# Performance work log

Hardware: AMD Instinct MI355X
Metric: run time of the kernel (lower is better)

## Reference

```python
"""Hybrid bidirectional encoder trunk: DEPTH post-norm (DeepNorm) residual layers.

Each layer:
  token mixing (parallel head groups, Hymba-style): ONE combined input projection of
  the normalised residual stream, columns partitioned into
    - attention head group: GQA (8 query heads, 2 kv heads, head_dim 128) with per-head
      RMS-normalised q/k and 2-D axial rotary positions (row = t // GRID_W, col = t % GRID_W),
      bidirectional, swept in 128-query blocks;
    - Hyena head group (order 2): width-3 centred short conv on [x0, x1, v], implicit
      per-channel two-sided long filters (FFN over sinusoidal position features times an
      exponential-decay window, separate forward / backward filters and decays), applied
      by one FFT convolution with zero padding to 2L, gated y = x0 * conv(x1 * v);
  each group output is RMS-normalised with its own gain, groups concatenated, ONE output
  projection; x <- LayerNorm(alpha * x + mix).
  channel mixing: gated MLP with a centred width-3 depthwise conv on the gate branch
  between the up-projection and GELU; x <- LayerNorm(alpha * x + ffn).

Input  x: (BATCH, SEQ, D_MODEL) float32.  Output: (BATCH, SEQ, D_MODEL).
"""
import math
import jax, jax.numpy as jnp
from jax import lax

D_MODEL = 2048
BATCH = 1
SEQ = 8192
DEPTH = 2

D_MIX = D_MODEL
ATT_WIDTH = D_MIX // 2
HYENA_WIDTH = D_MIX - ATT_WIDTH
HEAD_DIM = 128
N_Q_HEADS = ATT_WIDTH // HEAD_DIM
N_KV_HEADS = 2
GQA_GROUP = N_Q_HEADS // N_KV_HEADS
KV_WIDTH = N_KV_HEADS * HEAD_DIM
FILTER_EMB = 33
FILTER_HIDDEN = 64
DECAY_TARGET = 1e-2
FAST_DECAY_PCT = 0.3
SLOW_DECAY_PCT = 1.5
D_FF = 5504
GRID_W = 64
Q_BLOCK = 128
ROPE_THETA = 10000.0
ROW_DIMS = HEAD_DIM // 2
COL_DIMS = HEAD_DIM - ROW_DIMS
ALPHA = (2.0 * DEPTH) ** 0.25
BETA = (8.0 * DEPTH) ** -0.25
LN_EPS = 1e-5
RMS_EPS = 1e-6


def layer_norm(x, g, b):
    xf = x.astype(jnp.float32)
    mu = jnp.mean(xf, axis=-1, keepdims=True)
    var = jnp.mean(jnp.square(xf - mu), axis=-1, keepdims=True)
    return ((xf - mu) * lax.rsqrt(var + LN_EPS) * g + b).astype(x.dtype)


def rms_norm(x, g):
    xf = x.astype(jnp.float32)
    ms = jnp.mean(jnp.square(xf), axis=-1, keepdims=True)
    return (xf * lax.rsqrt(ms + RMS_EPS) * g).astype(x.dtype)


def dwconv3(x, w, b):
    """Centred depthwise conv over positions. x (B, L, C), w (3, C), b (C,)."""
    xp = jnp.pad(x, ((0, 0), (1, 1), (0, 0)))
    return xp[:, :-2] * w[0] + xp[:, 1:-1] * w[1] + xp[:, 2:] * w[2] + b


def rope_tables(L):
    """Axial 2-D rotary tables; rows computed from the sequence length."""
    rows = L // GRID_W
    row_pos = jnp.repeat(jnp.arange(rows, dtype=jnp.float32), GRID_W)
    col_pos = jnp.tile(jnp.arange(GRID_W, dtype=jnp.float32), rows)

    def axis_table(pos, dims):
        inv = ROPE_THETA ** (-jnp.arange(0, dims, 2, dtype=jnp.float32) / dims)
        ang = pos[:, None] * inv[None, :]
        ang = jnp.concatenate([ang, ang], axis=-1)
        return jnp.cos(ang), jnp.sin(ang)

    cos_r, sin_r = axis_table(row_pos, ROW_DIMS)
    cos_c, sin_c = axis_table(col_pos, COL_DIMS)
    return cos_r, sin_r, cos_c, sin_c


def rotate_half(x):
    x1, x2 = jnp.split(x, 2, axis=-1)
    return jnp.concatenate([-x2, x1], axis=-1)


def apply_axial_rope(x, tables):
    """x (B, L, H, HEAD_DIM): first ROW_DIMS dims rotate by row, rest by column."""
    cos_r, sin_r, cos_c, sin_c = tables
    xr, xc = x[..., :ROW_DIMS], x[..., ROW_DIMS:]
    xr = xr * cos_r[None, :, None, :] + rotate_half(xr) * sin_r[None, :, None, :]
    xc = xc * cos_c[None, :, None, :] + rotate_half(xc) * sin_c[None, :, None, :]
    return jnp.concatenate([xr, xc], axis=-1).astype(x.dtype)


def attention_group(q, k, v, q_g, k_g, tables):
    """Bidirectional GQA. q (B, L, ATT_WIDTH), k/v (B, L, KV_WIDTH) -> (B, L, ATT_WIDTH)."""
    B, L, _ = q.shape
    q = apply_axial_rope(rms_norm(q.reshape(B, L, N_Q_HEADS, HEAD_DIM), q_g), tables)
    k = apply_axial_rope(rms_norm(k.reshape(B, L, N_KV_HEADS, HEAD_DIM), k_g), tables)
    v = v.reshape(B, L, N_KV_HEADS, HEAD_DIM)
    q = q.reshape(B, L, N_KV_HEADS, GQA_GROUP, HEAD_DIM).transpose(0, 2, 3, 1, 4)
    k = k.transpose(0, 2, 1, 3)
    v = v.transpose(0, 2, 1, 3)
    nb = L // Q_BLOCK
    qb = jnp.moveaxis(q.reshape(B, N_KV_HEADS, GQA_GROUP, nb, Q_BLOCK, HEAD_DIM), 3, 0)
    scale = HEAD_DIM ** -0.5

    def block(qi):
        s = jnp.einsum('bhgqd,bhkd->bhgqk', qi, k).astype(jnp.float32) * scale
        p = jax.nn.softmax(s, axis=-1)
        return jnp.einsum('bhgqk,bhkd->bhgqd', p.astype(v.dtype), v)

    o = lax.map(block, qb)
    return o.transpose(1, 0, 4, 2, 3, 5).reshape(B, L, ATT_WIDTH)


def hyena_filters(L, w1, b1, f1, w2, b2, f2, w3, b3, decay):
    """Implicit two-sided long filters for positions 0..L-1 -> (h_fwd, h_bwd), each (L, C)."""
    bands = (FILTER_EMB - 1) // 2
    t = jnp.linspace(0.0, 1.0, L, dtype=jnp.float32)[:, None]
    w = 2.0 * math.pi * jnp.arange(L, dtype=jnp.float32)[:, None] / L
    f = jnp.linspace(1e-4, bands - 1, bands, dtype=jnp.float32)[None, :]
    z = jnp.concatenate([t, jnp.cos(f * w), -jnp.sin(f * w)], axis=-1)
    h = jnp.sin(f1 * (z @ w1 + b1))
    h = jnp.sin(f2 * (h @ w2 + b2))
    h = (h @ w3 + b3).astype(jnp.float32).reshape(L, 2, HYENA_WIDTH)
    h = h * jnp.exp(-t[:, :, None] * jnp.abs(decay).astype(jnp.float32)[None])
    h = h / jnp.sum(jnp.abs(h), axis=(0, 1), keepdims=True)
    return h[:, 0], h[:, 1]


def bidir_fftconv(z, h_fwd, h_bwd, skip):
    """y[t] = sum_d h_fwd[d] z[t-d] + sum_{d>=1} h_bwd[d] z[t+d] + skip * z[t]. z (B, L, C)."""
    L = z.shape[1]
    C = z.shape[2]
    kern = jnp.concatenate([h_fwd, jnp.zeros((1, C), jnp.float32), h_bwd[1:][::-1]], axis=0)
    K = jnp.fft.rfft(kern, n=2 * L, axis=0)
    Z = jnp.fft.rfft(z.astype(jnp.float32), n=2 * L, axis=1)
    y = jnp.fft.irfft(Z * K[None], n=2 * L, axis=1)[:, :L]
    return (y + z.astype(jnp.float32) * skip).astype(z.dtype)


def hyena_group(u, conv_w, conv_b, w1, b1, f1, w2, b2, f2, w3, b3, decay, skip):
    """Order-2 Hyena. u (B, L, 3 * HYENA_WIDTH) -> (B, L, HYENA_WIDTH)."""
    u = dwconv3(u, conv_w, conv_b)
    x0, x1, v = jnp.split(u, 3, axis=-1)
    h_fwd, h_bwd = hyena_filters(u.shape[1], w1, b1, f1, w2, b2, f2, w3, b3, decay)
    return x0 * bidir_fftconv(x1 * v, h_fwd, h_bwd, skip)


def setup_inputs(seed: int = 0) -> dict:
    key = jax.random.key(seed)
    ks = iter(jax.random.split(key, 48))

    def nrm(shape, scale):
        return jax.random.normal(next(ks), shape, jnp.float32) * scale

    def gain(shape):
        return 1.0 + nrm(shape, 0.1)

    s_in = D_MODEL ** -0.5
    x = nrm((BATCH, SEQ, D_MODEL), 1.0)
    ln_in_g = gain((D_MODEL,))
    ln_in_b = nrm((D_MODEL,), 0.02)
    w_q = nrm((DEPTH, D_MODEL, ATT_WIDTH), s_in)
    w_k = nrm((DEPTH, D_MODEL, KV_WIDTH), s_in)
    w_v = nrm((DEPTH, D_MODEL, KV_WIDTH), s_in * BETA)
    w_gates = nrm((DEPTH, D_MODEL, 2 * HYENA_WIDTH), s_in)
    w_hv = nrm((DEPTH, D_MODEL, HYENA_WIDTH), s_in * BETA)
    w_in = jnp.concatenate([w_q, w_k, w_v, w_gates, w_hv], axis=-1)
    q_norm_g = gain((DEPTH, HEAD_DIM))
    k_norm_g = gain((DEPTH, HEAD_DIM))
    hy_conv_w = nrm((DEPTH, 3, 3 * HYENA_WIDTH), 3 ** -0.5)
    hy_conv_b = nrm((DEPTH, 3 * HYENA_WIDTH), 0.02)
    filt_w1 = nrm((DEPTH, FILTER_EMB, FILTER_HIDDEN), FILTER_EMB ** -0.5)
    filt_b1 = nrm((DEPTH, FILTER_HIDDEN), 0.02)
    filt_f1 = gain((DEPTH, FILTER_HIDDEN))
    filt_w2 = nrm((DEPTH, FILTER_HIDDEN, FILTER_HIDDEN), FILTER_HIDDEN ** -0.5)
    filt_b2 = nrm((DEPTH, FILTER_HIDDEN), 0.02)
    filt_f2 = gain((DEPTH, FILTER_HIDDEN))
    filt_w3 = nrm((DEPTH, FILTER_HIDDEN, 2 * HYENA_WIDTH), FILTER_HIDDEN ** -0.5)
    filt_b3 = nrm((DEPTH, 2 * HYENA_WIDTH), 0.02)
    min_decay = abs(math.log(DECAY_TARGET)) / SLOW_DECAY_PCT
    max_decay = abs(math.log(DECAY_TARGET)) / FAST_DECAY_PCT
    base_decay = jnp.linspace(min_decay, max_decay, HYENA_WIDTH, dtype=jnp.float32)
    filt_decay = base_decay[None, None, :] * (1.0 + nrm((DEPTH, 2, HYENA_WIDTH), 0.05))
    hy_skip = nrm((DEPTH, HYENA_WIDTH), 0.1)
    att_out_g = gain((DEPTH, ATT_WIDTH))
    hy_out_g = gain((DEPTH, HYENA_WIDTH))
    w_out = nrm((DEPTH, D_MIX, D_MODEL), D_MIX ** -0.5 * BETA)
    b_out = nrm((DEPTH, D_MODEL), 0.02)
    ln1_g = gain((DEPTH, D_MODEL))
    ln1_b = nrm((DEPTH, D_MODEL), 0.02)
    w_up = nrm((DEPTH, D_MODEL, 2 * D_FF), s_in)
    b_up = nrm((DEPTH, 2 * D_FF), 0.02)
    ffn_conv_w = nrm((DEPTH, 3, D_FF), 3 ** -0.5)
    ffn_conv_b = nrm((DEPTH, D_FF), 0.02)
    w_down = nrm((DEPTH, D_FF, D_MODEL), D_FF ** -0.5 * BETA)
    b_down = nrm((DEPTH, D_MODEL), 0.02)
    ln2_g = gain((DEPTH, D_MODEL))
    ln2_b = nrm((DEPTH, D_MODEL), 0.02)
    return {
        "x": x, "ln_in_g": ln_in_g, "ln_in_b": ln_in_b, "w_in": w_in,
        "q_norm_g": q_norm_g, "k_norm_g": k_norm_g,
        "hy_conv_w": hy_conv_w, "hy_conv_b": hy_conv_b,
        "filt_w1": filt_w1, "filt_b1": filt_b1, "filt_f1": filt_f1,
        "filt_w2": filt_w2, "filt_b2": filt_b2, "filt_f2": filt_f2,
        "filt_w3": filt_w3, "filt_b3": filt_b3, "filt_decay": filt_decay, "hy_skip": hy_skip,
        "att_out_g": att_out_g, "hy_out_g": hy_out_g, "w_out": w_out, "b_out": b_out,
        "ln1_g": ln1_g, "ln1_b": ln1_b, "w_up": w_up, "b_up": b_up,
        "ffn_conv_w": ffn_conv_w, "ffn_conv_b": ffn_conv_b, "w_down": w_down, "b_down": b_down,
        "ln2_g": ln2_g, "ln2_b": ln2_b,
    }


def reference(x, ln_in_g, ln_in_b, w_in, q_norm_g, k_norm_g, hy_conv_w, hy_conv_b,
              filt_w1, filt_b1, filt_f1, filt_w2, filt_b2, filt_f2, filt_w3, filt_b3,
              filt_decay, hy_skip, att_out_g, hy_out_g, w_out, b_out, ln1_g, ln1_b,
              w_up, b_up, ffn_conv_w, ffn_conv_b, w_down, b_down, ln2_g, ln2_b):
    L = x.shape[1]
    tables = rope_tables(L)
    x = layer_norm(x, ln_in_g, ln_in_b)
    c_q = ATT_WIDTH
    c_k = c_q + KV_WIDTH
    c_v = c_k + KV_WIDTH
    for l in range(DEPTH):
        proj = x @ w_in[l]
        q, k, v, hy = proj[..., :c_q], proj[..., c_q:c_k], proj[..., c_k:c_v], proj[..., c_v:]
        a = rms_norm(attention_group(q, k, v, q_norm_g[l], k_norm_g[l], tables), att_out_g[l])
        h = rms_norm(hyena_group(hy, hy_conv_w[l], hy_conv_b[l], filt_w1[l], filt_b1[l], filt_f1[l],
                                 filt_w2[l], filt_b2[l], filt_f2[l], filt_w3[l], filt_b3[l],
                                 filt_decay[l], hy_skip[l]), hy_out_g[l])
        mix = jnp.concatenate([a, h], axis=-1) @ w_out[l] + b_out[l]
        x = layer_norm(ALPHA * x + mix, ln1_g[l], ln1_b[l])
        up = x @ w_up[l] + b_up[l]
        gate, val = jnp.split(up, 2, axis=-1)
        gate = dwconv3(gate, ffn_conv_w[l], ffn_conv_b[l])
        ffn = (jax.nn.gelu(gate) * val) @ w_down[l] + b_down[l]
        x = layer_norm(ALPHA * x + ffn, ln2_g[l], ln2_b[l])
    return x
```

## Files before the change

### kernel.hip

```cpp
#define MK_N_LAUNCHES 1
#include <hip/hip_runtime.h>
#include <hip/hip_bf16.h>
#include <cstdio>
#include <cstdint>
#include <cmath>
namespace pg8 {
#define PG8_LAS __attribute__((address_space(3)))
typedef unsigned short bf16_t;
typedef short bf16x8 __attribute__((ext_vector_type(8)));
typedef float f32x4 __attribute__((ext_vector_type(4)));
typedef unsigned u32x4 __attribute__((ext_vector_type(4)));
constexpr int BM = 256, BK = 64, HALF = 128, HTB = HALF * BK * 2  , STAGE_BYTES = 8 * HTB, NXCD = 8, WGM = 8;

__host__ __device__ __forceinline__ int lds_byte(int r, int c) { const int st = (r >> 4) * 2 + (c >> 5), rr = r & 15, cc = c & 31, ob = rr * 64 + cc * 2; return st * 1024 + (ob ^ (((ob >> 9) & 1) << 5)); }
__host__ __device__ __forceinline__ void stage_rc(int b, int& R, int& C) { const int st = b / 1024, sb = b % 1024, swz = sb ^ (((sb >> 9) & 1) << 5); R = (st >> 1) * 16 + swz / 64; C = (st & 1) * 32 + (swz % 64) / 2; }
__host__ __device__ __forceinline__ int perm32(int rho) { const int n = rho >> 4, i = rho & 15; return 8 * (i >> 2) + 4 * n + (i & 3); }

struct Unit { int pm, pn; };
struct Gemm { const bf16_t* A; const bf16_t* Bt; int M, N, K; };

struct StaticOrder {
    int nM, nN, nwg, G, c;
    __host__ __device__ void init(int M, int N, int G_, int c_) { nM = M / BM; nN = N / BM; nwg = nM * nN; G = G_; c = c_; }
    __host__ __device__ bool next(int i, Unit& u) const {
        const long L = (long)i * G + c; if (L >= nwg) return false;
        int wgid = (int)L; { const int q = nwg / NXCD, r = nwg % NXCD, xcd = wgid % NXCD, off = wgid / NXCD; wgid = (xcd < r ? xcd * (q + 1) : r * (q + 1) + (xcd - r) * q) + off; }
        const int nig = WGM * nN, gid = wgid / nig, fm = gid * WGM, gsz = (nM - fm) < WGM ? (nM - fm) : WGM;
        u.pm = fm + ((wgid % nig) % gsz); u.pn = (wgid % nig) / gsz; return true;
    }
    __device__ __forceinline__ void a_ready(const Unit&) const {}
    __device__ __forceinline__ void done(const Unit&) const {}
};

__device__ __forceinline__ unsigned cvt_pk_bf16(float lo, float hi) { unsigned r; asm volatile("v_cvt_pk_bf16_f32 %0, %1, %2" : "=v"(r) : "v"(lo), "v"(hi)); return r; }
typedef float f32x2 __attribute__((ext_vector_type(2)));
__device__ __forceinline__ f32x2 gelu_pk(f32x2 v) {
    const f32x2 av = __builtin_elementwise_abs(v), d = av * 0.2316418882f + 1.0f;
    f32x2 t; t.x = __builtin_amdgcn_rcpf(d.x); t.y = __builtin_amdgcn_rcpf(d.y);
    f32x2 q = t * 0.5307027145f + (-0.7265760135f); q = q * t + 0.7107068705f; q = q * t + (-0.142248368f); q = q * t + 0.127414796f; q = q * t;
    const f32x2 s = (v * v) * (-0.72134752044f);
    f32x2 e; e.x = __builtin_amdgcn_exp2f(s.x); e.y = __builtin_amdgcn_exp2f(s.y);
    const f32x2 m = v * (q * e), r = v - m;
    f32x2 o; o.x = v.x < 0.f ? m.x : r.x; o.y = v.y < 0.f ? m.y : r.y; return o;
}

template <int ACT  > struct EpiBf16 {
    static constexpr bool PERM = true, AFTER_DRAIN = false; static_assert(ACT == 0 || ACT == 1, "EpiBf16: ACT is 0 (none) or 1 (gelu_pk)");
    bf16_t* O; int ldc; const float* bias; int split_cols; size_t split_stride; float scale0;
    __device__ __forceinline__ void operator()(const f32x4 (&acc)[2][2][4][2], const Unit& u, int wr, int wc, int fr, int fq) const {
        const int row0 = u.pm * BM + wr * 64 + fr; int colt = u.pn * BM; bf16_t* base = O;
        float sc = 1.f; if (split_cols) { const int t = colt / split_cols; base += (size_t)t * split_stride; colt -= t * split_cols; if (t == 0) sc = scale0; }
        const int col0 = colt + wc * 32 + 8 * fq, bcol0 = u.pn * BM + wc * 32 + 8 * fq;
        f32x4 bv[2][2];
#pragma unroll
        for (int bj = 0; bj < 2; ++bj)
#pragma unroll
            for (int n = 0; n < 2; ++n) bv[bj][n] = bias ? *(const f32x4*)(bias + bcol0 + bj * HALF + 4 * n) : (f32x4){0.f, 0.f, 0.f, 0.f};
#pragma unroll
        for (int ai = 0; ai < 2; ++ai)
#pragma unroll
            for (int m = 0; m < 4; ++m) { bf16_t* rowp = base + (size_t)(row0 + ai * HALF + m * 16) * ldc + col0;
#pragma unroll
                for (int bj = 0; bj < 2; ++bj) { f32x4 v0 = acc[ai][bj][m][0] + bv[bj][0], v1 = acc[ai][bj][m][1] + bv[bj][1];
                    if (ACT == 1) { f32x2 a = gelu_pk((f32x2){v0[0], v0[1]}), b = gelu_pk((f32x2){v0[2], v0[3]}), c = gelu_pk((f32x2){v1[0], v1[1]}), d = gelu_pk((f32x2){v1[2], v1[3]});
                        v0 = (f32x4){a.x, a.y, b.x, b.y}; v1 = (f32x4){c.x, c.y, d.x, d.y}; }
                    v0 = v0 * sc; v1 = v1 * sc; u32x4 w; w.x = cvt_pk_bf16(v0[0], v0[1]); w.y = cvt_pk_bf16(v0[2], v0[3]); w.z = cvt_pk_bf16(v1[0], v1[1]); w.w = cvt_pk_bf16(v1[2], v1[3]);
                    *(u32x4*)(rowp + bj * HALF) = w; } }
    }
};
struct EpiResid {
    static constexpr bool PERM = false, AFTER_DRAIN = false;
    float* X; int ldc; const float* bias; float alpha;
    __device__ __forceinline__ void operator()(const f32x4 (&acc)[2][2][4][2], const Unit& u, int wr, int wc, int fr, int fq) const {
        const int row0 = u.pm * BM + wr * 64 + fr, col0 = u.pn * BM + wc * 32 + 4 * fq;
        f32x4 bv[2][2];
#pragma unroll
        for (int bj = 0; bj < 2; ++bj)
#pragma unroll
            for (int n = 0; n < 2; ++n) bv[bj][n] = *(const f32x4*)(bias + col0 + bj * HALF + n * 16);
#pragma unroll
        for (int ai = 0; ai < 2; ++ai)
#pragma unroll
            for (int m = 0; m < 4; ++m) { float* rowp = X + (size_t)(row0 + ai * HALF + m * 16) * ldc + col0;
#pragma unroll
                for (int bj = 0; bj < 2; ++bj)
#pragma unroll
                    for (int n = 0; n < 2; ++n) { const f32x4 xv = *(const f32x4*)(rowp + bj * HALF + n * 16); *(f32x4*)(rowp + bj * HALF + n * 16) = xv * alpha + acc[ai][bj][m][n] + bv[bj][n]; }
                asm volatile("" ::: "memory"); }
    }
};
template <class Epi, class Sched, bool ALIGN_EPI = false, bool SP2 = false>
__device__ __forceinline__ void gemm_phase(PG8_LAS unsigned char* lds, const Gemm g, const Sched& S, const Epi& E, const int tid) {
    const int wid = __builtin_amdgcn_readfirstlane(tid >> 6), lane = tid & 63, wr = wid >> 2, wc = wid & 3, fr = lane & 15, fq = lane >> 4;
    const int K = g.K, nt = K / BK;
    unsigned voffA[2], voffB[2];
#pragma unroll
    for (int i = 0; i < 2; ++i) { int R, C; stage_rc(tid * 16 + i * 8192, R, C); const int Rb = Epi::PERM ? ((R & ~31) + perm32(R & 31)) : R;
        voffA[i] = (unsigned)(R * K + C) * 2u; voffB[i] = (unsigned)(Rb * K + C) * 2u; }
    const size_t kstep = (size_t)(BK * 2);
    const size_t hstep = (size_t)HALF * K * 2;
    const size_t tstep = 2 * hstep;
    const unsigned ldsw = (unsigned)wid * 1024u;
    const int aoff = lds_byte(wr * 64 + fr, fq * 8), boff = lds_byte(wc * 32 + fr, fq * 8);
#define PG8_SA(b, h) (((b) * 2 + (h)) * HTB)
#define PG8_SB(b, h) ((4 + (b) * 2 + (h)) * HTB)
#define PG8_STAGE(bufoff, gbase, voff) do { _Pragma("unroll") for (int _i = 0; _i < 2; ++_i) \
        __builtin_amdgcn_global_load_lds((const unsigned*)((const char*)(gbase) + (voff)[_i]), (PG8_LAS unsigned*)(lds + (bufoff) + ldsw + _i * 8192), 16, 0, 0); } while (0)
#define PG8_LDA(dst, b, h) do { _Pragma("unroll") for (int m = 0; m < 4; ++m) _Pragma("unroll") for (int k = 0; k < 2; ++k) dst[m][k] = *(const PG8_LAS bf16x8*)(lds + PG8_SA(b, h) + aoff + m * 2048 + k * 1024); } while (0)
#define PG8_LDB(dst, b, h) do { _Pragma("unroll") for (int n = 0; n < 2; ++n) _Pragma("unroll") for (int k = 0; k < 2; ++k) dst[n][k] = *(const PG8_LAS bf16x8*)(lds + PG8_SB(b, h) + boff + n * 2048 + k * 1024); } while (0)
#define PG8_MMA(ai, bj, At, Bt) do { __builtin_amdgcn_s_setprio(1); _Pragma("unroll") for (int m = 0; m < 4; ++m) _Pragma("unroll") for (int n = 0; n < 2; ++n) _Pragma("unroll") for (int k = 0; k < 2; ++k) \
        acc[ai][bj][m][n] = __builtin_amdgcn_mfma_f32_16x16x32_bf16(Bt[n][k], At[m][k], acc[ai][bj][m][n], 0, 0, 0); __builtin_amdgcn_s_setprio(0); } while (0)
#define PG8_WAIT_V(n) asm volatile("s_waitcnt vmcnt(" #n ")" ::: "memory")
#define PG8_WAIT_L(n) asm volatile("s_waitcnt lgkmcnt(" #n ")" ::: "memory")
#define PG8_BAR __builtin_amdgcn_s_barrier()
#define PG8_SCHED __builtin_amdgcn_sched_barrier(0)
    Unit cur, nxt; int ui = 0;
    if (!S.next(0, cur)) return;
    f32x4 acc[2][2][4][2];
#pragma unroll
    for (int a = 0; a < 2; ++a)
#pragma unroll
        for (int b = 0; b < 2; ++b)
#pragma unroll
            for (int m = 0; m < 4; ++m)
#pragma unroll
                for (int n = 0; n < 2; ++n) acc[a][b][m][n] = (f32x4){0.f, 0.f, 0.f, 0.f};
    bf16x8 At[4][2], B0[2][2], B1[2][2];
    const char* cA = (const char*)g.A + (size_t)cur.pm * tstep; const char* cB = (const char*)g.Bt + (size_t)cur.pn * tstep;
    S.a_ready(cur);
    if constexpr (SP2) {
        PG8_STAGE(PG8_SB(0, 0), cB, voffB); PG8_STAGE(PG8_SB(0, 1), cB + hstep, voffB); PG8_STAGE(PG8_SA(0, 0), cA, voffA); PG8_STAGE(PG8_SA(0, 1), cA + hstep, voffA);
        if (wr == 1) PG8_BAR;
        PG8_WAIT_V(2); PG8_BAR;
        PG8_STAGE(PG8_SB(1, 0), cB + kstep, voffB); PG8_STAGE(PG8_SA(1, 0), cA + kstep, voffA); PG8_STAGE(PG8_SB(1, 1), cB + hstep + kstep, voffB);
        PG8_WAIT_V(6); PG8_BAR;
    } else {
        PG8_STAGE(PG8_SB(0, 0), cB, voffB); PG8_STAGE(PG8_SA(0, 0), cA, voffA); PG8_STAGE(PG8_SB(0, 1), cB + hstep, voffB); PG8_STAGE(PG8_SA(0, 1), cA + hstep, voffA);
        if (wr == 1) PG8_BAR;
        PG8_WAIT_V(4); PG8_BAR;
        PG8_STAGE(PG8_SB(1, 0), cB + kstep, voffB); PG8_STAGE(PG8_SA(1, 0), cA + kstep, voffA); PG8_STAGE(PG8_SB(1, 1), cB + hstep + kstep, voffB);
        PG8_WAIT_V(6); PG8_BAR;
    }
    for (;;) {
        const bool has_next = S.next(ui + 1, nxt);
        const char* nA = has_next ? (const char*)g.A + (size_t)nxt.pm * tstep : cA; const char* nB = has_next ? (const char*)g.Bt + (size_t)nxt.pn * tstep : cB;
        for (int t = 0; t < nt; t += 2) {
            const bool last = (t == nt - 2);
            const char* a1 = cA + (size_t)(t + 1) * kstep;
            const char* a2 = last ? nA : cA + (size_t)(t + 2) * kstep; const char* b2 = last ? nB : cB + (size_t)(t + 2) * kstep;
            const char* a3 = a2 + kstep; const char* b3 = b2 + kstep;
            if (last && has_next) S.a_ready(nxt);
            if constexpr (SP2) {
            PG8_LDB(B0, 0, 0); PG8_LDB(B1, 0, 1); PG8_SCHED; PG8_LDA(At, 0, 0); PG8_STAGE(PG8_SA(1, 1), a1 + hstep, voffA);
            PG8_WAIT_V(8); PG8_WAIT_L(0); PG8_BAR; PG8_MMA(0, 0, At, B0); PG8_MMA(0, 1, At, B1); PG8_BAR; PG8_SCHED;
            PG8_LDA(At, 0, 1); PG8_STAGE(PG8_SB(0, 0), b2, voffB); PG8_STAGE(PG8_SB(0, 1), b2 + hstep, voffB); PG8_STAGE(PG8_SA(0, 0), a2, voffA);
            PG8_WAIT_V(8); PG8_WAIT_L(0); PG8_BAR; PG8_MMA(1, 0, At, B0); PG8_MMA(1, 1, At, B1); PG8_BAR; PG8_SCHED;
            PG8_LDB(B0, 1, 0); PG8_LDB(B1, 1, 1); PG8_SCHED; PG8_LDA(At, 1, 0); PG8_STAGE(PG8_SA(0, 1), a2 + hstep, voffA);
            PG8_WAIT_V(8); PG8_WAIT_L(0); PG8_BAR; PG8_MMA(0, 0, At, B0); PG8_MMA(0, 1, At, B1); PG8_BAR; PG8_SCHED;
            PG8_LDA(At, 1, 1); PG8_STAGE(PG8_SB(1, 0), b3, voffB); PG8_STAGE(PG8_SB(1, 1), b3 + hstep, voffB); PG8_STAGE(PG8_SA(1, 0), a3, voffA);
            PG8_WAIT_V(8); PG8_WAIT_L(0); PG8_BAR; PG8_MMA(1, 0, At, B0); PG8_MMA(1, 1, At, B1); PG8_BAR; PG8_SCHED;
            } else {
            PG8_LDB(B0, 0, 0); PG8_SCHED; PG8_LDA(At, 0, 0); PG8_STAGE(PG8_SA(1, 1), a1 + hstep, voffA);
            PG8_WAIT_L(8); PG8_BAR; PG8_WAIT_L(0); PG8_MMA(0, 0, At, B0); PG8_BAR; PG8_SCHED;
            PG8_LDB(B1, 0, 1); PG8_STAGE(PG8_SB(0, 0), b2, voffB);
            PG8_BAR; PG8_WAIT_L(0); PG8_MMA(0, 1, At, B1); PG8_BAR;
            PG8_LDA(At, 0, 1); PG8_STAGE(PG8_SA(0, 0), a2, voffA);
            PG8_BAR; PG8_WAIT_L(0); PG8_MMA(1, 0, At, B0); PG8_BAR; PG8_SCHED;
            PG8_STAGE(PG8_SB(0, 1), b2 + hstep, voffB);
            PG8_WAIT_V(6); PG8_BAR; PG8_MMA(1, 1, At, B1); PG8_BAR;
            PG8_LDB(B0, 1, 0); PG8_SCHED; PG8_LDA(At, 1, 0); PG8_STAGE(PG8_SA(0, 1), a2 + hstep, voffA);
            PG8_WAIT_L(8); PG8_BAR; PG8_WAIT_L(0); PG8_MMA(0, 0, At, B0); PG8_BAR; PG8_SCHED;
            PG8_LDB(B1, 1, 1); PG8_STAGE(PG8_SB(1, 0), b3, voffB);
            PG8_BAR; PG8_WAIT_L(0); PG8_MMA(0, 1, At, B1); PG8_BAR;
            PG8_LDA(At, 1, 1); PG8_STAGE(PG8_SA(1, 0), a3, voffA);
            PG8_BAR; PG8_WAIT_L(0); PG8_MMA(1, 0, At, B0); PG8_BAR; PG8_SCHED;
            PG8_STAGE(PG8_SB(1, 1), b3 + hstep, voffB);
            PG8_WAIT_V(6); PG8_BAR; PG8_MMA(1, 1, At, B1); PG8_BAR;
            }
        }
        if constexpr (ALIGN_EPI) { if (wr == 0) PG8_BAR; }
        if constexpr (!Epi::AFTER_DRAIN) { E(acc, cur, wr, wc, fr, fq); S.done(cur); }
        if (!has_next) break;
#pragma unroll
        for (int a = 0; a < 2; ++a)
#pragma unroll
            for (int b = 0; b < 2; ++b)
#pragma unroll
                for (int m = 0; m < 4; ++m)
#pragma unroll
                    for (int n = 0; n < 2; ++n) acc[a][b][m][n] = (f32x4){0.f, 0.f, 0.f, 0.f};
        cur = nxt; cA = nA; cB = nB; ++ui;
        if constexpr (ALIGN_EPI) { if (wr == 1) PG8_BAR; }
    }
    PG8_WAIT_V(0);
    if constexpr (!ALIGN_EPI) { if (wr == 0) PG8_BAR; }
    PG8_BAR;
    if constexpr (Epi::AFTER_DRAIN) { E.fused(acc, cur, wr, wc, fr, fq, lds, wid, lane); S.done(cur); }
#undef PG8_SA
#undef PG8_SB
#undef PG8_STAGE
#undef PG8_LDA
#undef PG8_LDB
#undef PG8_MMA
#undef PG8_WAIT_V
#undef PG8_WAIT_L
#undef PG8_BAR
#undef PG8_SCHED
}
}
#ifndef PG8_SP2
#define PG8_SP2 true
#endif
#ifndef PG8_ALIGN
#define PG8_ALIGN true
#endif
namespace att {
using bf16 = __hip_bfloat16;
constexpr int   D = 128, NW = 8, QBLK = 32, KVBLK = 64;
constexpr float SCALE = 0.088388347648318440f;
constexpr float THR = 8.f;
constexpr int SDEPTH = 2;
constexpr int LDQ = 4608, LDK = 4608, LDO = 1024;
constexpr size_t SHM_V = KVBLK * D * 2, SHM_K = KVBLK * D * 2, SHM_ATTN = 2 * SHM_V + 2 * SHM_K + NW * 64 * 4;
using bf16x8 = __attribute__((ext_vector_type(8))) short;
using s16x4  = __attribute__((ext_vector_type(4))) short;
using f32x16 = __attribute__((ext_vector_type(16))) float;
using f32x8  = __attribute__((ext_vector_type(8))) float;
using u32x4  = __attribute__((ext_vector_type(4))) unsigned;
#define KSWZ(row, colB) ((row) * 256 + ((colB) ^ (((row) & 7) << 4)))
#define SBAR() __builtin_amdgcn_sched_barrier(0)
__device__ __forceinline__ int crow(int r, int hi) { return (r & 3) + 8 * (r >> 2) + 4 * hi; }
__device__ __forceinline__ unsigned cvtpk(float lo, float hi) {
  unsigned r; asm volatile("v_cvt_pk_bf16_f32 %0, %1, %2" : "=v"(r) : "v"(lo), "v"(hi)); return r;
}
template <typename TIn> struct Stage;
template <> struct Stage<bf16>  { using T = bf16x8;
  __device__ static __forceinline__ T ld8(const bf16* p) { return *reinterpret_cast<const bf16x8*>(p); }
  __device__ static __forceinline__ bf16x8 tobf(T x) { return x; } };
template <> struct Stage<float> { using T = f32x8;
  __device__ static __forceinline__ T ld8(const float* p) { return *reinterpret_cast<const f32x8*>(p); }
  __device__ static __forceinline__ bf16x8 tobf(T x) {
    u32x4 w = {cvtpk(x[0], x[1]), cvtpk(x[2], x[3]), cvtpk(x[4], x[5]), cvtpk(x[6], x[7])}; return *reinterpret_cast<bf16x8*>(&w); } };

__device__ __forceinline__ void partialSM(f32x16& p0, f32x16& p1, float& m_reg, float& mn, float& alpha) {
  constexpr float C = SCALE * 1.4426950408889634f;
  float pmax = p0[0]; for (int r = 1; r < 16; ++r) pmax = fmaxf(pmax, p0[r]); for (int r = 0; r < 16; ++r) pmax = fmaxf(pmax, p1[r]);
  { auto rr = __builtin_amdgcn_permlane32_swap(__float_as_uint(pmax), __float_as_uint(pmax), false, false);
    pmax = fmaxf(__uint_as_float(rr[0]), __uint_as_float(rr[1])); }
  if (__builtin_expect(__all(pmax - m_reg <= THR / SCALE), 1)) { mn = m_reg; alpha = 1.f; }
  else { mn = fmaxf(m_reg, pmax); alpha = __builtin_amdgcn_exp2f((m_reg - mn) * C); m_reg = mn; }
  float mnC = -mn * C;
  for (int r = 0; r < 16; ++r) p0[r] = fmaf(p0[r], C, mnC); for (int r = 0; r < 16; ++r) p1[r] = fmaf(p1[r], C, mnC);
  for (int r = 0; r < 16; ++r) p0[r] = __builtin_amdgcn_exp2f(p0[r]);
}
__device__ __forceinline__ void finishSM(f32x16& p0, f32x16& p1, float alpha, float& l_reg, bf16x8& pa0, bf16x8& pa1, bf16x8& pa2, bf16x8& pa3) {
  for (int r = 0; r < 16; ++r) p1[r] = __builtin_amdgcn_exp2f(p1[r]);
  float ps = 0; for (int r = 0; r < 16; ++r) ps += p0[r]; for (int r = 0; r < 16; ++r) ps += p1[r];
  { auto rr = __builtin_amdgcn_permlane32_swap(__float_as_uint(ps), __float_as_uint(ps), false, false);
    ps = __uint_as_float(rr[0]) + __uint_as_float(rr[1]); }
  l_reg = l_reg * alpha + ps;
#define PK4(P, BASE, OUT) do { unsigned a0 = cvtpk(P[BASE + 0], P[BASE + 1]), a1 = cvtpk(P[BASE + 2], P[BASE + 3]);   \
    unsigned b0 = cvtpk(P[BASE + 4], P[BASE + 5]), b1 = cvtpk(P[BASE + 6], P[BASE + 7]);                              \
    auto r0 = __builtin_amdgcn_permlane32_swap(a0, b0, false, false); auto r1 = __builtin_amdgcn_permlane32_swap(a1, b1, false, false); \
    u32x4 w = {r0[0], r1[0], r0[1], r1[1]}; OUT = *reinterpret_cast<bf16x8*>(&w); } while (0)
  PK4(p0, 0, pa0); PK4(p0, 8, pa1); PK4(p1, 0, pa2); PK4(p1, 8, pa3);
#undef PK4
}
__device__ __forceinline__ void qkt(f32x16& p0, f32x16& p1, const bf16* Ks, const bf16x8* qr, int r32, int hi) {
  p0 = f32x16{}; p1 = f32x16{};
  for (int d0 = 0; d0 < 8; ++d0) { int cb = (d0 * 16 + hi * 8) * 2;
    bf16x8 b0 = *reinterpret_cast<const bf16x8*>((const char*)Ks + KSWZ(r32, cb));
    bf16x8 b1 = *reinterpret_cast<const bf16x8*>((const char*)Ks + KSWZ(32 + r32, cb));
    p0 = __builtin_amdgcn_mfma_f32_32x32x16_bf16(b0, qr[d0], p0, 0, 0, 0);
    p1 = __builtin_amdgcn_mfma_f32_32x32x16_bf16(b1, qr[d0], p1, 0, 0, 0); }
}
__device__ __forceinline__ int v_st(int k, int c) { const int kk = (k & ~0xC) | ((k & 4) << 1) | ((k & 8) >> 1); return ((kk >> 3) * 4 + (c >> 5)) * 512 + ((kk & 7) * 32 + (c & 31)) * 2; }
__device__ __forceinline__ int v_rd_base(int lane) { return ((lane & 3) << 3) | (((lane >> 2) & 3) << 6) | (((lane >> 4) & 1) << 5) | (((lane >> 5) & 1) << 8); }
constexpr int v_rd_off(int d0, int ks, int half) { return d0 * 512 + ks * 4096 + half * 2048; }
template <int OFF> __device__ __forceinline__ s16x4 tr_read(int vb) {
  s16x4 r; asm volatile("ds_read_b64_tr_b16 %0, %1 offset:%2" : "=&v"(r) : "v"(vb), "i"(OFF) : "memory"); return r;
}
template <int D0> __device__ __forceinline__ void pv_one(f32x16& od, int vb, bf16x8 pa0, bf16x8 pa1, bf16x8 pa2, bf16x8 pa3) {
  const s16x4 l0 = tr_read<v_rd_off(D0, 0, 0)>(vb), h0 = tr_read<v_rd_off(D0, 0, 1)>(vb), l1 = tr_read<v_rd_off(D0, 1, 0)>(vb), h1 = tr_read<v_rd_off(D0, 1, 1)>(vb);
  const s16x4 l2 = tr_read<v_rd_off(D0, 2, 0)>(vb), h2 = tr_read<v_rd_off(D0, 2, 1)>(vb), l3 = tr_read<v_rd_off(D0, 3, 0)>(vb), h3 = tr_read<v_rd_off(D0, 3, 1)>(vb);
  asm volatile("s_waitcnt lgkmcnt(0)" ::: "memory"); SBAR();
#define PK(L, H) (bf16x8){L[0], L[1], L[2], L[3], H[0], H[1], H[2], H[3]}
  od = __builtin_amdgcn_mfma_f32_32x32x16_bf16(pa0, PK(l0, h0), od, 0, 0, 0);
  od = __builtin_amdgcn_mfma_f32_32x32x16_bf16(pa1, PK(l1, h1), od, 0, 0, 0);
  od = __builtin_amdgcn_mfma_f32_32x32x16_bf16(pa2, PK(l2, h2), od, 0, 0, 0);
  od = __builtin_amdgcn_mfma_f32_32x32x16_bf16(pa3, PK(l3, h3), od, 0, 0, 0);
#undef PK
}
__device__ __forceinline__ void pv_d0(f32x16* o, int vb, bf16x8 pa0, bf16x8 pa1, bf16x8 pa2, bf16x8 pa3) {
  pv_one<0>(o[0], vb, pa0, pa1, pa2, pa3); pv_one<1>(o[1], vb, pa0, pa1, pa2, pa3); pv_one<2>(o[2], vb, pa0, pa1, pa2, pa3); pv_one<3>(o[3], vb, pa0, pa1, pa2, pa3);
}

template <typename TQ>
__device__ __forceinline__ void attn_dense_body(const TQ* __restrict__ Qb, const bf16* __restrict__ Kh, const bf16* __restrict__ Vh,
                                                float* __restrict__ Ob, int seq, char* lds, const int tid) {
  using St = Stage<bf16>; using SQ = Stage<TQ>;
  const int wid = tid >> 6, lane = tid & 63, r32 = lane & 31, hi = lane >> 5;
  bf16* V_lds = (bf16*)lds; bf16* K_lds = (bf16*)(lds + 2 * SHM_V);
  float* ws = (float*)(lds + 2 * SHM_V + 2 * SHM_K) + wid * 64; float* li_l = ws; float* al_l = ws + 32;
  float m_reg = -1e30f, l_reg = 0; f32x16 o[4] = {}; bf16x8 qr[8];
  const TQ* Qw = Qb + (long)(wid * QBLK + r32) * LDQ + hi * 8;
#pragma unroll
  for (int d0 = 0; d0 < 8; ++d0) qr[d0] = SQ::tobf(SQ::ld8(Qw + d0 * 16));
  const int sr = tid >> 4, sc = (tid & 15) * 8, vst0 = v_st(sr, sc), vst1 = v_st(32 + sr, sc);
  const int vb0 = (int)(uintptr_t)V_lds + v_rd_base(lane);
  struct { typename St::T vs0, vs1, ks0, ks1; } sr_[SDEPTH];
#define SLOAD(i, k0) do { sr_[i].vs0 = St::ld8(&Vh[(long)((k0) + sr) * LDK + sc]); sr_[i].vs1 = St::ld8(&Vh[(long)((k0) + 32 + sr) * LDK + sc]); \
    sr_[i].ks0 = St::ld8(&Kh[(long)((k0) + sr) * LDK + sc]); sr_[i].ks1 = St::ld8(&Kh[(long)((k0) + 32 + sr) * LDK + sc]); } while (0)
#define SWRITE(b, i) do { *(bf16x8*)((char*)V_lds + (b) * SHM_V + vst0) = St::tobf(sr_[i].vs0);          \
    *(bf16x8*)((char*)V_lds + (b) * SHM_V + vst1) = St::tobf(sr_[i].vs1); int kc = sc * 2;               \
    *(bf16x8*)((char*)K_lds + (b) * SHM_K + KSWZ(sr, kc)) = St::tobf(sr_[i].ks0);                       \
    *(bf16x8*)((char*)K_lds + (b) * SHM_K + KSWZ(32 + sr, kc)) = St::tobf(sr_[i].ks1); } while (0)
#define SWAIT() do { if constexpr (SDEPTH == 2) asm volatile("s_waitcnt vmcnt(4)" ::: "memory"); else asm volatile("s_waitcnt vmcnt(0)" ::: "memory"); } while (0)
#define RESC(a) do { if (__any((a) < 1.f)) { if (hi == 0) al_l[r32] = (a); asm volatile("s_waitcnt lgkmcnt(0)" ::: "memory"); \
    for (int d = 0; d < 4; ++d) for (int r = 0; r < 16; ++r) o[d][r] *= al_l[crow(r, hi)]; } } while (0)
  f32x16 pA0, pA1, pB0, pB1; float mnA, mnB, alA, alB; bf16x8 pa0, pa1, pa2, pa3; const int NT = seq / KVBLK;
  constexpr int SE = 0, SO = SDEPTH - 1;
  SLOAD(SE, 0); asm volatile("s_waitcnt vmcnt(0)" ::: "memory"); SWRITE(0, SE); __syncthreads();
  qkt(pA0, pA1, K_lds, qr, r32, hi); partialSM(pA0, pA1, m_reg, mnA, alA);
  SLOAD(SO, KVBLK); if constexpr (SDEPTH == 2) { if (2 < NT) SLOAD(SE, 2 * KVBLK); }
  SWAIT(); SWRITE(1, SO); __syncthreads();
  for (int j = 1; j + 1 < NT; j += 2) {
    SBAR(); qkt(pB0, pB1, (bf16*)((char*)K_lds + SHM_K), qr, r32, hi);
    finishSM(pA0, pA1, alA, l_reg, pa0, pa1, pa2, pa3); SBAR();
    SLOAD(SO, (j + SDEPTH) * KVBLK); SBAR();
    pv_d0(o, vb0, pa0, pa1, pa2, pa3); partialSM(pB0, pB1, m_reg, mnB, alB);
    __syncthreads(); SWAIT(); SWRITE(0, SE);
    RESC(alB); __syncthreads();
    SBAR(); qkt(pA0, pA1, K_lds, qr, r32, hi);
    finishSM(pB0, pB1, alB, l_reg, pa0, pa1, pa2, pa3); SBAR();
    if (SDEPTH == 1 || j + 3 < NT) SLOAD(SE, (j + 1 + SDEPTH) * KVBLK); SBAR();
    pv_d0(o, vb0 + (int)SHM_V, pa0, pa1, pa2, pa3); partialSM(pA0, pA1, m_reg, mnA, alA);
    __syncthreads(); SWAIT(); SWRITE(1, SO);
    RESC(alA); __syncthreads();
  }
  SBAR(); qkt(pB0, pB1, (bf16*)((char*)K_lds + SHM_K), qr, r32, hi);
  finishSM(pA0, pA1, alA, l_reg, pa0, pa1, pa2, pa3); SBAR();
  pv_d0(o, vb0, pa0, pa1, pa2, pa3); partialSM(pB0, pB1, m_reg, mnB, alB);
  __syncthreads(); RESC(alB);
  finishSM(pB0, pB1, alB, l_reg, pa0, pa1, pa2, pa3); SBAR();
  pv_d0(o, vb0 + (int)SHM_V, pa0, pa1, pa2, pa3);
  if (hi == 0) li_l[r32] = l_reg; asm volatile("s_waitcnt lgkmcnt(0)" ::: "memory");
  float rli[16];
#pragma unroll
  for (int r = 0; r < 16; ++r) rli[r] = __builtin_amdgcn_rcpf(li_l[crow(r, hi)]);
  float* Ow = Ob + (long)(wid * QBLK) * LDO;
#pragma unroll
  for (int r = 0; r < 16; ++r) { int orow = crow(r, hi);
    for (int d0 = 0; d0 < 4; ++d0) Ow[(long)orow * LDO + d0 * 32 + r32] = o[d0][r] * rli[r]; }
#undef SLOAD
#undef SWRITE
#undef SWAIT
#undef RESC
}
}

#ifndef MK_N_LAUNCHES
#define MK_N_LAUNCHES 1
#endif
constexpr int NWAVES = 8, NTHR = 512;
constexpr int NPHASES = 22;
constexpr int L = 8192, DM = 2048, DIN = 4608, AW = 1024, HWD = 1024, DFF = 5504, NUP = 11008, NFFT = 16384, DEPTH = 2;
constexpr int C_K = 1024, C_V = 1280, C_HY = 1536;
constexpr float ALPHA = 1.4142135623730951f;
constexpr float LN_EPS = 1e-5f, RMS_EPS = 1e-6f;
constexpr size_t MiB = 1u << 20;
constexpr size_t WS_CTL = 0, CTL_ZERO_BYTES = 1 * MiB;
constexpr size_t WS_TWID = 1 * MiB;
constexpr size_t WS_ROPE = 1 * MiB + 128 * 1024;
constexpr size_t WS_HID2 = 2 * MiB;
constexpr size_t WS_WIN = 8 * MiB, WIN_STRIDE = (size_t)DIN * DM * 2;
constexpr size_t WS_WOUT = 44 * MiB, WOUT_STRIDE = (size_t)DM * DM * 2;
constexpr size_t WS_WUP = 60 * MiB, WUP_STRIDE = (size_t)NUP * DM * 2;
constexpr size_t WS_WDN = 146 * MiB, WDN_STRIDE = (size_t)DM * DFF * 2;
constexpr size_t WS_KAB = 190 * MiB, KAB_STRIDE = 64 * MiB;
constexpr size_t WS_XN = 318 * MiB;
constexpr size_t WS_S = 350 * MiB;
constexpr size_t WS_PROJ = WS_S, WS_X0 = WS_S + 72 * MiB, WS_ZT = WS_S + 88 * MiB, WS_YT = WS_S + 120 * MiB, WS_AO = WS_S + 152 * MiB, WS_MIXA = WS_S + 184 * MiB;
constexpr size_t WS_UP = WS_S, WS_G = WS_S + 172 * MiB, WS_END = WS_S + 258 * MiB;
static_assert(WS_WIN + 2 * WIN_STRIDE <= WS_WOUT && WS_WOUT + 2 * WOUT_STRIDE <= WS_WUP && WS_WUP + 2 * WUP_STRIDE <= WS_WDN && WS_WDN + 2 * WDN_STRIDE <= WS_KAB, "weights map");
static_assert((size_t)L * DIN * 2 <= 72 * MiB && (size_t)L * NUP * 2 <= 172 * MiB && (size_t)L * DFF * 2 <= 86 * MiB, "scratch map");
constexpr int CW_BAR = 4096;
constexpr int RING_BYTES = 131072, EXTRA_OFF = 131072, LDSCTL_OFF = 131072 + 8192, MISC_OFF = LDSCTL_OFF + 320, LDS_BYTES = 147456;

#define GAS __attribute__((address_space(1)))
#define LAS __attribute__((address_space(3)))
typedef unsigned short bf16;
typedef unsigned v4u __attribute__((ext_vector_type(4)));
typedef unsigned v2u __attribute__((ext_vector_type(2)));
typedef float f32x4 __attribute__((ext_vector_type(4)));
typedef float f2 __attribute__((ext_vector_type(2)));
typedef GAS unsigned gu32;
#define LDS_WAIT() asm volatile("s_waitcnt lgkmcnt(0)" ::: "memory")
#define VM_WAIT() asm volatile("s_waitcnt vmcnt(0)" ::: "memory")
__device__ __forceinline__ unsigned f2bf(float f) { unsigned u = __builtin_bit_cast(unsigned, f); return (u + 0x7fffu + ((u >> 16) & 1u)) >> 16; }
__device__ __forceinline__ unsigned pk2(float lo, float hi) { return f2bf(lo) | (f2bf(hi) << 16); }
__device__ __forceinline__ float bflo(unsigned w) { return __builtin_bit_cast(float, w << 16); }
__device__ __forceinline__ float bfhi(unsigned w) { return __builtin_bit_cast(float, w & 0xffff0000u); }
__device__ __forceinline__ float bf1(unsigned short h) { return __builtin_bit_cast(float, (unsigned)h << 16); }

#define XB_TMO      128
#define XB_XCNT(j)  (256  + 64 * (j))
#define XB_XSUB(j)  (1280 + 64 * (j))
#define XB_XGEN(j)  (2304 + 64 * (j))
#define XB_TOP      3328
#define XB_TOPGEN   3392
#define XCD_BAR_WORDS 3456
#define XB_SPIN_CAP (1u << 18)
__device__ __forceinline__ unsigned xb_ld(unsigned* p)              { return __hip_atomic_load(p, __ATOMIC_RELAXED, __HIP_MEMORY_SCOPE_AGENT); }
__device__ __forceinline__ unsigned xb_add(unsigned* p, unsigned v) { return __hip_atomic_fetch_add(p, v, __ATOMIC_RELAXED, __HIP_MEMORY_SCOPE_AGENT); }
__device__ __forceinline__ unsigned xb_xcc_id() { return (unsigned)__builtin_amdgcn_s_getreg((3 << 11) | 20) & 0xFu; }
#define XB_SPIN(cond, bar) do { unsigned _sp = 0; while (cond) { __builtin_amdgcn_s_sleep(1); \
    if ((++_sp & 255u) == 0u) { if (xb_ld(&(bar)[XB_TMO])) break; if (_sp > XB_SPIN_CAP) { atomicAdd(&(bar)[XB_TMO], 1u); break; } } } } while (0)
struct XcdBarrier { unsigned* bar; unsigned x; volatile LAS unsigned* st; };
__device__ __forceinline__ XcdBarrier xcd_barrier_post(unsigned* bar, volatile LAS unsigned* st) {
    XcdBarrier b; b.bar = bar; b.x = xb_xcc_id(); b.st = st;
    if (threadIdx.x == 0) (void)xb_add(&bar[XB_XCNT(b.x)], 1u);
    return b;
}
__device__ __forceinline__ void xcd_barrier_complete(unsigned* bar, unsigned x, unsigned& nloc, unsigned& nx) {
    const unsigned G = gridDim.x * gridDim.y * gridDim.z;
    unsigned sum, cnt, mine, sp = 0u;
    for (;;) {
        sum = 0u; cnt = 0u; mine = 0u;
#pragma unroll
        for (unsigned j = 0; j < 16; ++j) { const unsigned c = xb_ld(&bar[XB_XCNT(j)]); sum += c; cnt += (c > 0u) ? 1u : 0u; mine = (j == x) ? c : mine; }
        if (sum == G) break;
        __builtin_amdgcn_s_sleep(1);
        if ((++sp & 255u) == 0u) { if (xb_ld(&bar[XB_TMO])) break; if (sp > XB_SPIN_CAP) { atomicAdd(&bar[XB_TMO], 1u); break; } }
    }
    nloc = mine > 0u ? mine : 1u; nx = cnt > 0u ? cnt : 1u;
}
__device__ __forceinline__ void xcd_barrier(const XcdBarrier& b) {
    asm volatile("s_waitcnt vmcnt(0)" ::: "memory");
    __syncthreads();
    if (threadIdx.x == 0) {
        unsigned* bar = b.bar;
        __builtin_amdgcn_s_waitcnt(0);
        unsigned nloc = b.st[0], nx = b.st[1];
        if (nloc == 0u) { xcd_barrier_complete(bar, b.x, nloc, nx); b.st[0] = nloc; b.st[1] = nx; }
        const unsigned old = xb_add(&bar[XB_XSUB(b.x)], 1u);
        const unsigned gen = old / nloc;
        if (old + 1u == (gen + 1u) * nloc) {
            __builtin_amdgcn_fence(__ATOMIC_RELEASE, "agent");
            asm volatile("s_waitcnt vmcnt(0)" ::: "memory");
            const unsigned og = xb_add(&bar[XB_TOP], 1u);
            const unsigned tg = og / nx;
            if (og + 1u == (tg + 1u) * nx) xb_add(&bar[XB_TOPGEN], 1u);
            else XB_SPIN(xb_ld(&bar[XB_TOPGEN]) == tg, bar);
            __builtin_amdgcn_fence(__ATOMIC_ACQUIRE, "agent");
            xb_add(&bar[XB_XGEN(b.x)], 1u);
            asm volatile("s_waitcnt vmcnt(0)" ::: "memory");
        } else {
            XB_SPIN(xb_ld(&bar[XB_XGEN(b.x)]) == gen, bar);
            __builtin_amdgcn_fence(__ATOMIC_ACQUIRE, "agent");
            asm volatile("s_waitcnt vmcnt(0)" ::: "memory");
        }
    }
    __syncthreads();
}

struct Frame {
    LAS unsigned char* lds;
    volatile LAS unsigned* MISC;
    int tid, lane, wave, G, bid;
    unsigned char* ws;
};
__device__ __forceinline__ float wave_sum(float v) {
#pragma unroll
    for (int o = 1; o < 64; o <<= 1) v += __shfl_xor(v, o);
    return v;
}
__device__ __forceinline__ float block_sum(float v, LAS float* red, int wave, int lane) {
    v = wave_sum(v);
    __syncthreads();
    if (lane == 0) red[wave] = v;
    __syncthreads();
    float s = 0.f;
#pragma unroll
    for (int w = 0; w < NWAVES; ++w) s += red[w];
    return s;
}

__device__ __forceinline__ void p0_transpose_item(const float* W, int K, int N, bf16* WT, LAS float* scr, int item, int lane) {
    const int nblk = N / 32, kb = item / nblk, nb = item % nblk, k0 = 64 * kb, n0 = 32 * nb;
#pragma unroll 8
    for (int i = 0; i < 32; ++i) { const int kk = 2 * i + (lane >> 5); scr[kk * 33 + (lane & 31)] = W[(size_t)(k0 + kk) * N + n0 + (lane & 31)]; }
    LDS_WAIT(); asm volatile("" ::: "memory");
    const int c = lane & 7;
#pragma unroll
    for (int j = 0; j < 4; ++j) { const int n = (lane >> 3) + 8 * j; const LAS float* s = scr + (8 * c) * 33 + n;
        v4u o; o.x = pk2(s[0 * 33], s[1 * 33]); o.y = pk2(s[2 * 33], s[3 * 33]); o.z = pk2(s[4 * 33], s[5 * 33]); o.w = pk2(s[6 * 33], s[7 * 33]);
        *(GAS v4u*)(WT + (size_t)(n0 + n) * K + k0 + 8 * c) = o; }
    LDS_WAIT(); asm volatile("" ::: "memory");
}
__device__ __forceinline__ void ln_row(const float* xin, const float* g, const float* b, float* xout, bf16* xn, int lane) {
    const f32x4* xr = (const f32x4*)xin + lane;
    f32x4 v[8]; float s = 0.f;
#pragma unroll
    for (int j = 0; j < 8; ++j) { v[j] = xr[64 * j]; s += (v[j].x + v[j].y) + (v[j].z + v[j].w); }
    const float mean = wave_sum(s) * (1.f / DM); float s2 = 0.f;
#pragma unroll
    for (int j = 0; j < 8; ++j) { v[j] = v[j] - mean; s2 += (v[j].x * v[j].x + v[j].y * v[j].y) + (v[j].z * v[j].z + v[j].w * v[j].w); }
    const float rstd = 1.f / sqrtf(wave_sum(s2) * (1.f / DM) + LN_EPS);
    f32x4* xo = (f32x4*)xout + lane; v2u* o8 = (v2u*)xn + lane;
#pragma unroll
    for (int j = 0; j < 8; ++j) { const f32x4 gv = ((const f32x4*)g)[64 * j + lane], bv = ((const f32x4*)b)[64 * j + lane];
        const f32x4 o = v[j] * rstd * gv + bv; xo[64 * j] = o; v2u w; w.x = pk2(o.x, o.y); w.y = pk2(o.z, o.w); o8[64 * j] = w; }
}

__device__ __forceinline__ f2 cmul(f2 a, f2 b) { return (f2){a.x * b.x - a.y * b.y, a.x * b.y + a.y * b.x}; }
__device__ __forceinline__ int rev4(int p) { const unsigned x = __brev((unsigned)p) >> 18; return (int)(((x & 0x1555u) << 1) | ((x >> 1) & 0x1555u)); }
template <int LQ> __device__ __forceinline__ void fft_pass_fwd(LAS f2* X, const f2* TW, int tid) {
    constexpr int q = 1 << LQ, n = 4 * q, tws = NFFT / n;
#pragma unroll 2
    for (int i = 0; i < 8; ++i) {
        const int b = tid + NTHR * i, blk = b >> LQ, j = b & (q - 1), base = blk * n + j;
        const f2 a0 = X[base], a1 = X[base + q], a2 = X[base + 2 * q], a3 = X[base + 3 * q];
        const f2 t0 = a0 + a2, t1 = a0 - a2, t2 = a1 + a3, d = a1 - a3; const f2 t3 = (f2){d.y, -d.x};
        f2 y0 = t0 + t2, y1 = t1 + t3, y2 = t0 - t2, y3 = t1 - t3;
        if (LQ > 0) { const f2 w1 = TW[j * tws], w2 = cmul(w1, w1), w3 = cmul(w2, w1); y1 = cmul(y1, w1); y2 = cmul(y2, w2); y3 = cmul(y3, w3); }
        X[base] = y0; X[base + q] = y1; X[base + 2 * q] = y2; X[base + 3 * q] = y3;
    }
    __syncthreads();
}
template <int LQ> __device__ __forceinline__ void fft_pass_inv(LAS f2* X, const f2* TW, int tid) {
    constexpr int q = 1 << LQ, n = 4 * q, tws = NFFT / n;
#pragma unroll 2
    for (int i = 0; i < 8; ++i) {
        const int b = tid + NTHR * i, blk = b >> LQ, j = b & (q - 1), base = blk * n + j;
        f2 u0 = X[base], u1 = X[base + q], u2 = X[base + 2 * q], u3 = X[base + 3 * q];
        if (LQ > 0) { f2 w1 = TW[j * tws]; w1.y = -w1.y; const f2 w2 = cmul(w1, w1), w3 = cmul(w2, w1); u1 = cmul(u1, w1); u2 = cmul(u2, w2); u3 = cmul(u3, w3); }
        const f2 t0 = u0 + u2, t1 = u0 - u2, t2 = u1 + u3, d = u1 - u3; const f2 t3 = (f2){-d.y, d.x};
        X[base] = t0 + t2; X[base + q] = t1 + t3; X[base + 2 * q] = t0 - t2; X[base + 3 * q] = t1 - t3;
    }
    __syncthreads();
}
__device__ __forceinline__ void fft_fwd(LAS f2* X, const f2* TW, int tid) {
    fft_pass_fwd<12>(X, TW, tid); fft_pass_fwd<10>(X, TW, tid); fft_pass_fwd<8>(X, TW, tid); fft_pass_fwd<6>(X, TW, tid);
    fft_pass_fwd<4>(X, TW, tid); fft_pass_fwd<2>(X, TW, tid); fft_pass_fwd<0>(X, TW, tid);
}
__device__ __forceinline__ void fft_inv(LAS f2* X, const f2* TW, int tid) {
    fft_pass_inv<0>(X, TW, tid); fft_pass_inv<2>(X, TW, tid); fft_pass_inv<4>(X, TW, tid); fft_pass_inv<6>(X, TW, tid);
    fft_pass_inv<8>(X, TW, tid); fft_pass_inv<10>(X, TW, tid); fft_pass_inv<12>(X, TW, tid);
}
__device__ __forceinline__ int pw_freq(int wave, int i, int lane) { return ((lane & 31) << 8) | ((wave * 16 + i) << 1) | (lane >> 5); }

struct FiltIn { const float* w3; const float* b3; const float* decay; };
__device__ __forceinline__ void kab_unit(const Frame& F, const FiltIn fi, int l, int pr) {
    LAS f2* X = (LAS f2*)F.lds;
    LAS float* wsub = (LAS float*)(F.lds + EXTRA_OFF);
    LAS float* red = (LAS float*)(F.lds + EXTRA_OFF + 1024);
    const f2* TW = (const f2*)(F.ws + WS_TWID);
    const float* hid = (const float*)(F.ws + WS_HID2) + (size_t)l * L * 64;
    const int c0 = 2 * pr, tid = F.tid;
    if (tid < 256) { const int j = tid >> 2, q = tid & 3; wsub[tid] = fi.w3[((size_t)l * 64 + j) * 2048 + (q >> 1) * 1024 + c0 + (q & 1)]; }
    float b3v[4], dec[4];
#pragma unroll
    for (int q = 0; q < 4; ++q) { b3v[q] = fi.b3[l * 2048 + (q >> 1) * 1024 + c0 + (q & 1)]; dec[q] = fabsf(fi.decay[(l * 2 + (q >> 1)) * 1024 + c0 + (q & 1)]); }
    __syncthreads();
    float sa = 0.f, sb = 0.f;
#pragma unroll 1
    for (int i = 0; i < 16; ++i) {
        const int t = tid + NTHR * i; const f32x4* row = (const f32x4*)(hid + (size_t)t * 64);
        float a0 = b3v[0], a1 = b3v[1], a2 = b3v[2], a3 = b3v[3];
#pragma unroll 4
        for (int j4 = 0; j4 < 16; ++j4) { const f32x4 h = row[j4];
#pragma unroll
            for (int e = 0; e < 4; ++e) { const f32x4 w = *(const LAS f32x4*)(wsub + (4 * j4 + e) * 4); a0 += h[e] * w.x; a1 += h[e] * w.y; a2 += h[e] * w.z; a3 += h[e] * w.w; } }
        const float tl = (float)t * (1.0f / (float)(L - 1));
        a0 *= expf(-tl * dec[0]); a1 *= expf(-tl * dec[1]); a2 *= expf(-tl * dec[2]); a3 *= expf(-tl * dec[3]);
        sa += fabsf(a0) + fabsf(a2); sb += fabsf(a1) + fabsf(a3);
        X[t] = (f2){a0, a1};
        if (t >= 1) X[NFFT - t] = (f2){a2, a3};
    }
    sa = block_sum(sa, red, F.wave, F.lane); sb = block_sum(sb, red, F.wave, F.lane);
    const float ka = 1.0f / (sa * (float)NFFT), kb = 1.0f / (sb * (float)NFFT);
#pragma unroll 2
    for (int i = 0; i < 16; ++i) {
        const int t = tid + NTHR * i;
        f2 v = X[t]; v.x *= ka; v.y *= kb; X[t] = v;
        if (t >= 1) { f2 w = X[NFFT - t]; w.x *= ka; w.y *= kb; X[NFFT - t] = w; }
    }
    if (tid == 0) X[L] = (f2){0.f, 0.f};
    __syncthreads();
    fft_fwd(X, TW, tid);
    f32x4* KAB = (f32x4*)(F.ws + WS_KAB + (size_t)l * KAB_STRIDE) + (size_t)pr * 8192;
#pragma unroll 2
    for (int i = 0; i < 16; ++i) {
        const int k = pw_freq(F.wave, i, F.lane), idx = (i * 8 + F.wave) * 64 + F.lane;
        f32x4 o;
        if (k == 0) { const f2 k0 = X[0], kh = X[rev4(NFFT / 2)]; o = (f32x4){k0.x, kh.x, k0.y, kh.y}; }
        else { const f2 K1 = X[rev4(k)], K2 = X[rev4(NFFT - k)];
            o = (f32x4){0.5f * (K1.x + K2.x), 0.5f * (K1.y - K2.y), 0.5f * (K1.y + K2.y), -0.5f * (K1.x - K2.x)}; }
        KAB[idx] = o;
    }
    __syncthreads();
}

__device__ __forceinline__ void conv_unit(const Frame& F, const float* skip, int l, int pr) {
    LAS f2* X = (LAS f2*)F.lds;
    const f2* TW = (const f2*)(F.ws + WS_TWID);
    const int c0 = 2 * pr, tid = F.tid;
    const float* za = (const float*)(F.ws + WS_ZT) + (size_t)c0 * L; const float* zb = za + L;
#pragma unroll 4
    for (int i = 0; i < 16; ++i) { const int t = tid + NTHR * i; X[t] = (f2){za[t], zb[t]}; X[L + t] = (f2){0.f, 0.f}; }
    __syncthreads();
    fft_fwd(X, TW, tid);
    const f32x4* KAB = (const f32x4*)(F.ws + WS_KAB + (size_t)l * KAB_STRIDE) + (size_t)pr * 8192;
#pragma unroll 2
    for (int i = 0; i < 16; ++i) {
        const int k = pw_freq(F.wave, i, F.lane), idx = (i * 8 + F.wave) * 64 + F.lane;
        const f32x4 kv = KAB[idx];
        if (k == 0) { const int ph = rev4(NFFT / 2); const f2 x0 = X[0], xh = X[ph]; X[0] = (f2){x0.x * kv.x, x0.y * kv.z}; X[ph] = (f2){xh.x * kv.y, xh.y * kv.w}; }
        else { const int p = rev4(k), pp = rev4(NFFT - k); const f2 X1 = X[p], X2 = X[pp];
            const f2 A = (f2){0.5f * (X1.x + X2.x), 0.5f * (X1.y - X2.y)}, B = (f2){0.5f * (X1.y + X2.y), -0.5f * (X1.x - X2.x)};
            const f2 P = cmul(A, (f2){kv.x, kv.y}), Q = cmul(B, (f2){kv.z, kv.w});
            X[p] = (f2){P.x - Q.y, P.y + Q.x}; X[pp] = (f2){P.x + Q.y, Q.x - P.y}; }
    }
    __syncthreads();
    fft_inv(X, TW, tid);
    const float ska = skip[l * HWD + c0], skb = skip[l * HWD + c0 + 1];
    float* ya = (float*)(F.ws + WS_YT) + (size_t)c0 * L; float* yb = ya + L;
#pragma unroll 4
    for (int i = 0; i < 16; ++i) { const int t = tid + NTHR * i; const f2 y = X[t]; ya[t] = y.x + ska * za[t]; yb[t] = y.y + skb * zb[t]; }
    __syncthreads();
}

struct Args { const float* in[32]; float* out; unsigned char* ws; int ph_lo, ph_hi; };
enum { I_X = 0, I_LNIN_G, I_LNIN_B, I_WIN, I_QG, I_KG, I_HCW, I_HCB, I_FW1, I_FB1, I_FF1, I_FW2, I_FB2, I_FF2, I_FW3, I_FB3, I_DECAY, I_SKIP, I_AOG, I_HOG, I_WOUT, I_BOUT,
       I_LN1G, I_LN1B, I_WUP, I_BUP, I_FCW, I_FCB, I_WDN, I_BDN, I_LN2G, I_LN2B };

__global__ void __launch_bounds__(NTHR, 2) mk_fwd(Args args) {
    extern __shared__ __attribute__((aligned(16))) unsigned char lds[];
    volatile LAS unsigned* const MISCp = (volatile LAS unsigned*)((LAS unsigned char*)lds + MISC_OFF);
    unsigned char* const ws0 = args.ws;
    for (int u = threadIdx.x; u < (LDS_BYTES - LDSCTL_OFF) / 4; u += NTHR) ((LAS unsigned*)((LAS unsigned char*)lds + LDSCTL_OFF))[u] = 0u;
    __syncthreads();
    XcdBarrier bar; bar.bar = (unsigned*)(ws0 + WS_CTL) + CW_BAR; bar.x = 0; bar.st = nullptr;
    if (MK_N_LAUNCHES == 1) bar = xcd_barrier_post((unsigned*)(ws0 + WS_CTL) + CW_BAR, MISCp + 8);
    const int lo = args.ph_lo, hi = args.ph_hi;
#ifdef DBG_ONLY
#define INP(k) ((k) == DBG_ONLY && lo <= (k) && (k) < hi)
#define INL(o) ((o) + 2 == DBG_ONLY && lo <= P + (o) && P + (o) < hi)
#else
#define INP(k) (lo <= (k) && (k) < hi)
#define INL(o) (lo <= P + (o) && P + (o) < hi)
#endif
#define SEAMK(k) do { if (lo <= (k) && (k) + 1 < hi) xcd_barrier(bar); } while (0)
#define KAS __attribute__((address_space(4)))
#define PF(LV) int tid_ = threadIdx.x, l_ = (LV), bid_ = blockIdx.x; const KAS unsigned char* ka_ = (const KAS unsigned char*)__builtin_amdgcn_kernarg_segment_ptr(); \
    asm volatile("" : "+v"(tid_), "+s"(l_), "+s"(bid_), "+s"(ka_)); \
    unsigned char* const ws = *(unsigned char* const KAS*)(ka_ + 264); float* const XF = *(float* const KAS*)(ka_ + 256); bf16* const XN = (bf16*)(ws + WS_XN); \
    Frame F; F.lds = (LAS unsigned char*)lds; F.MISC = MISCp; F.tid = tid_; F.lane = tid_ & 63; F.wave = __builtin_amdgcn_readfirstlane(tid_ >> 6); F.G = gridDim.x; F.bid = bid_; F.ws = ws; \
    const int l = l_; const int gw = F.bid * NWAVES + F.wave, NGW = F.G * NWAVES, gtid = F.bid * NTHR + F.tid, NGT = F.G * NTHR; (void)l; (void)gw; (void)NGW; (void)gtid; (void)NGT; (void)XF; (void)XN;
#define AIN(i) (*(const float* const KAS*)(ka_ + 8 * (i)))

    if (INP(0)) { PF(0);
        LAS float* scr = (LAS float*)(F.lds + F.wave * 16384);
        constexpr int I_IN = (DM / 64) * (DIN / 32), I_OUT = (DM / 64) * (DM / 32), I_UP = (DM / 64) * (NUP / 32), I_DN = (DFF / 64) * (DM / 32), I_LAYER = I_IN + I_OUT + I_UP + I_DN;
        for (int it = gw; it < DEPTH * I_LAYER; it += NGW) {
            const int l = it / I_LAYER; int r = it % I_LAYER;
            if (r < I_IN) { p0_transpose_item(AIN(I_WIN) + (size_t)l * DM * DIN, DM, DIN, (bf16*)(ws + WS_WIN + l * WIN_STRIDE), scr, r, F.lane); continue; } r -= I_IN;
            if (r < I_OUT) { p0_transpose_item(AIN(I_WOUT) + (size_t)l * DM * DM, DM, DM, (bf16*)(ws + WS_WOUT + l * WOUT_STRIDE), scr, r, F.lane); continue; } r -= I_OUT;
            if (r < I_UP) { p0_transpose_item(AIN(I_WUP) + (size_t)l * DM * NUP, DM, NUP, (bf16*)(ws + WS_WUP + l * WUP_STRIDE), scr, r, F.lane); continue; } r -= I_UP;
            p0_transpose_item(AIN(I_WDN) + (size_t)l * DFF * DM, DFF, DM, (bf16*)(ws + WS_WDN + l * WDN_STRIDE), scr, r, F.lane);
        }
        for (int m = gw; m < L; m += NGW) ln_row(AIN(I_X) + (size_t)m * DM, AIN(I_LNIN_G), AIN(I_LNIN_B), XF + (size_t)m * DM, XN + (size_t)m * DM, F.lane);
        for (int k = gtid; k < NFFT; k += NGT) { double s, c; sincospi(2.0 * (double)k / (double)NFFT, &s, &c); ((f2*)(ws + WS_TWID))[k] = (f2){(float)c, (float)(-s)}; }
        for (int e = gtid; e < 128 * 32; e += NGT) { const int p = e >> 5, i = e & 31; const double th = pow(10000.0, -(double)i / 32.0), ang = (double)p * th; ((f2*)(ws + WS_ROPE))[e] = (f2){(float)cos(ang), (float)sin(ang)}; }
        for (int it = gw; it < DEPTH * L; it += NGW) {
            const int l = it / L, t = it % L, lane = F.lane;
            const float* w1 = AIN(I_FW1) + l * 33 * 64; const float* w2 = AIN(I_FW2) + l * 64 * 64;
            const double wt = 6.283185307179586476925 * (double)t / (double)L, fb = 1e-4 + (double)(lane & 15) * ((15.0 - 1e-4) / 15.0);
            double sn, cs; sincos(fb * wt, &sn, &cs);
            const float cz = (float)cs, sz = (float)(-sn);
            float a = AIN(I_FB1)[l * 64 + lane] + ((float)t * (1.0f / (float)(L - 1))) * w1[lane];
#pragma unroll
            for (int i = 0; i < 16; ++i) a += __shfl(cz, i) * w1[(1 + i) * 64 + lane];
#pragma unroll
            for (int i = 0; i < 16; ++i) a += __shfl(sz, i) * w1[(17 + i) * 64 + lane];
            const float h1 = sinf(AIN(I_FF1)[l * 64 + lane] * a);
            float a2 = AIN(I_FB2)[l * 64 + lane];
#pragma unroll 8
            for (int i = 0; i < 64; ++i) a2 += __shfl(h1, i) * w2[i * 64 + lane];
            ((float*)(ws + WS_HID2))[((size_t)l * L + t) * 64 + lane] = sinf(AIN(I_FF2)[l * 64 + lane] * a2);
        }
    }
    SEAMK(0);
    if (INP(1)) { PF(0);
        const FiltIn fi{AIN(I_FW3), AIN(I_FB3), AIN(I_DECAY)};
        for (int u = F.bid; u < DEPTH * 512; u += F.G) kab_unit(F, fi, u >> 9, u & 511);
    }
    SEAMK(1);

    for (int lv = 0; lv < DEPTH; ++lv) {
        const int P = 2 + 10 * lv;
        if (INL(0)) { PF(lv); bf16* const PROJ = (bf16*)(ws + WS_PROJ); (void)PROJ;
            pg8::Gemm g{XN, (const bf16*)(ws + WS_WIN + l * WIN_STRIDE), L, DIN, DM}; pg8::StaticOrder S; S.init(L, DIN, F.G, F.bid);
            pg8::EpiBf16<0> E{PROJ, DIN, nullptr, 0, 0, 1.f};
            pg8::gemm_phase<pg8::EpiBf16<0>, pg8::StaticOrder, PG8_ALIGN, PG8_SP2>(F.lds, g, S, E, F.tid);
        }
        SEAMK(P + 0);
        if (INL(1)) { PF(lv); bf16* const PROJ = (bf16*)(ws + WS_PROJ); (void)PROJ;
            const f2* ROPE = (const f2*)(ws + WS_ROPE);
            const float* qg = AIN(I_QG) + l * 128; const float* kg = AIN(I_KG) + l * 128;
            for (int it = gw; it < L * 160 / 64; it += NGW) {
                const int g = it * 64 + F.lane, t = g / 160, cc = g % 160, head = cc >> 4, sub = cc & 15;
                bf16* p = PROJ + (size_t)t * DIN + cc * 8;
                const v4u raw = *(const v4u*)p;
                float v[8] = {bflo(raw.x), bfhi(raw.x), bflo(raw.y), bfhi(raw.y), bflo(raw.z), bfhi(raw.z), bflo(raw.w), bfhi(raw.w)};
                float ss = 0.f;
#pragma unroll
                for (int e = 0; e < 8; ++e) ss += v[e] * v[e];
                ss += __shfl_xor(ss, 1); ss += __shfl_xor(ss, 2); ss += __shfl_xor(ss, 4); ss += __shfl_xor(ss, 8);
                const float rinv = 1.0f / sqrtf(ss * (1.0f / 128.0f) + RMS_EPS);
                const float* gp = (head < 8 ? qg : kg) + sub * 8;
                const int pos = (sub < 8) ? (t >> 6) : (t & 63), sub8 = sub & 7;
                const f2* rp = ROPE + pos * 32 + (sub8 & 3) * 8;
                float o[8];
#pragma unroll
                for (int e = 0; e < 8; ++e) v[e] = v[e] * rinv * gp[e];
#pragma unroll
                for (int e = 0; e < 8; ++e) { const float pv = __shfl_xor(v[e], 4); const f2 cs = rp[e]; o[e] = (sub8 < 4) ? (v[e] * cs.x - pv * cs.y) : (v[e] * cs.x + pv * cs.y); }
                v4u w; w.x = pk2(o[0], o[1]); w.y = pk2(o[2], o[3]); w.z = pk2(o[4], o[5]); w.w = pk2(o[6], o[7]);
                *(v4u*)p = w;
            }
            LAS float* scr = (LAS float*)(F.lds + F.wave * 16384);
            const float* cw = AIN(I_HCW) + (size_t)l * 3 * 3072; const float* cb = AIN(I_HCB) + (size_t)l * 3072;
            bf16* X0 = (bf16*)(ws + WS_X0); float* ZT = (float*)(ws + WS_ZT);
            for (int it = gw; it < (L / 32) * (HWD / 64); it += NGW) {
                const int tb = it / (HWD / 64), cbk = it % (HWD / 64), t0 = tb * 32, c = cbk * 64 + F.lane;
                float w0[3], w1[3], w2[3], bb[3], um[3], uc[3], un[3];
#pragma unroll
                for (int gI = 0; gI < 3; ++gI) { const int col = gI * 1024 + c; w0[gI] = cw[col]; w1[gI] = cw[3072 + col]; w2[gI] = cw[2 * 3072 + col]; bb[gI] = cb[col];
                    const bf16* up = PROJ + C_HY + col;
                    um[gI] = (t0 > 0) ? bf1(up[(size_t)(t0 - 1) * DIN]) : 0.f; uc[gI] = bf1(up[(size_t)t0 * DIN]); }
                for (int tt = 0; tt < 32; ++tt) {
                    const int t = t0 + tt;
                    float r[3];
#pragma unroll
                    for (int gI = 0; gI < 3; ++gI) { const bf16* up = PROJ + C_HY + gI * 1024 + c;
                        un[gI] = (t + 1 < L) ? bf1(up[(size_t)(t + 1) * DIN]) : 0.f;
                        r[gI] = w0[gI] * um[gI] + w1[gI] * uc[gI] + w2[gI] * un[gI] + bb[gI]; um[gI] = uc[gI]; uc[gI] = un[gI]; }
                    X0[(size_t)t * HWD + c] = (bf16)f2bf(r[0]);
                    scr[tt * 65 + F.lane] = r[1] * r[2];
                }
                LDS_WAIT(); asm volatile("" ::: "memory");
#pragma unroll 4
                for (int i = 0; i < 32; ++i) { const int cl = 2 * i + (F.lane >> 5), tt = F.lane & 31; ZT[(size_t)(cbk * 64 + cl) * L + t0 + tt] = scr[tt * 65 + cl]; }
                LDS_WAIT(); asm volatile("" ::: "memory");
            }
        }
        SEAMK(P + 1);
        if (INL(2)) { PF(lv); bf16* const PROJ = (bf16*)(ws + WS_PROJ); (void)PROJ;
#ifndef DBG_NOATT
            for (int u = F.bid; u < 256; u += F.G) {
                const int x = u & 7, qb = u >> 3, kvh = x >> 2, hq = x;
                const att::bf16* Q = (const att::bf16*)PROJ + (size_t)(qb * 256) * DIN + hq * 128;
                const att::bf16* Kp = (const att::bf16*)PROJ + C_K + kvh * 128;
                const att::bf16* Vp = (const att::bf16*)PROJ + C_V + kvh * 128;
                float* O = (float*)(ws + WS_AO) + (size_t)(qb * 256) * AW + hq * 128;
                att::attn_dense_body<att::bf16>(Q, Kp, Vp, O, L, (char*)lds, F.tid);
                __syncthreads();
            }
#endif
#ifndef DBG_NOCONV
            for (int u = F.bid; u < 512; u += F.G) conv_unit(F, AIN(I_SKIP), l, u);
#endif
        }
        SEAMK(P + 2);
        if (INL(3)) { PF(lv); bf16* const PROJ = (bf16*)(ws + WS_PROJ); (void)PROJ;
            LAS float* T = (LAS float*)F.lds;
            const float* YT = (const float*)(ws + WS_YT); const float* AO = (const float*)(ws + WS_AO); const bf16* X0 = (const bf16*)(ws + WS_X0);
            bf16* MIXA = (bf16*)(ws + WS_MIXA);
            const float* ag = AIN(I_AOG) + l * AW; const float* hg = AIN(I_HOG) + l * HWD;
            for (int it = F.bid; it < L / 16; it += F.G) {
                const int t0 = it * 16;
#pragma unroll
                for (int h = 0; h < 2; ++h) { const int c = F.tid + NTHR * h; const f32x4* src = (const f32x4*)(YT + (size_t)c * L + t0);
#pragma unroll
                    for (int q = 0; q < 4; ++q) { const f32x4 v = src[q]; T[c * 17 + 4 * q] = v.x; T[c * 17 + 4 * q + 1] = v.y; T[c * 17 + 4 * q + 2] = v.z; T[c * 17 + 4 * q + 3] = v.w; } }
                __syncthreads();
#pragma unroll
                for (int s = 0; s < 2; ++s) {
                    const int tt = 2 * F.wave + s, t = t0 + tt;
                    f32x4 a[4]; float ss = 0.f;
#pragma unroll
                    for (int j = 0; j < 4; ++j) { a[j] = ((const f32x4*)(AO + (size_t)t * AW))[64 * j + F.lane]; ss += (a[j].x * a[j].x + a[j].y * a[j].y) + (a[j].z * a[j].z + a[j].w * a[j].w); }
                    const float ra = 1.0f / sqrtf(wave_sum(ss) * (1.0f / AW) + RMS_EPS);
#pragma unroll
                    for (int j = 0; j < 4; ++j) { const f32x4 gv = ((const f32x4*)ag)[64 * j + F.lane]; const f32x4 o = a[j] * ra * gv;
                        v2u w; w.x = pk2(o.x, o.y); w.y = pk2(o.z, o.w); ((v2u*)(MIXA + (size_t)t * DM))[64 * j + F.lane] = w; }
                    float h0[8], h1[8]; float sh = 0.f;
#pragma unroll
                    for (int k = 0; k < 8; ++k) { const int c = 2 * F.lane + 128 * k; const unsigned xw = *(const unsigned*)(X0 + (size_t)t * HWD + c);
                        h0[k] = bflo(xw) * T[c * 17 + tt]; h1[k] = bfhi(xw) * T[(c + 1) * 17 + tt]; sh += h0[k] * h0[k] + h1[k] * h1[k]; }
                    const float rh = 1.0f / sqrtf(wave_sum(sh) * (1.0f / HWD) + RMS_EPS);
#pragma unroll
                    for (int k = 0; k < 8; ++k) { const int c = 2 * F.lane + 128 * k; const f2 gv = *(const f2*)(hg + c);
                        *(unsigned*)(MIXA + (size_t)t * DM + AW + c) = pk2(h0[k] * rh * gv.x, h1[k] * rh * gv.y); }
                }
                __syncthreads();
            }
        }
        SEAMK(P + 3);
        if (INL(4)) { PF(lv); bf16* const PROJ = (bf16*)(ws + WS_PROJ); (void)PROJ;
            pg8::Gemm g{(const bf16*)(ws + WS_MIXA), (const bf16*)(ws + WS_WOUT + l * WOUT_STRIDE), L, DM, DM}; pg8::StaticOrder S; S.init(L, DM, F.G, F.bid);
            pg8::EpiResid E{XF, DM, AIN(I_BOUT) + l * DM, ALPHA};
            pg8::gemm_phase<pg8::EpiResid, pg8::StaticOrder, PG8_ALIGN, PG8_SP2>(F.lds, g, S, E, F.tid);
        }
        SEAMK(P + 4);
        if (INL(5)) { PF(lv); bf16* const PROJ = (bf16*)(ws + WS_PROJ); (void)PROJ; for (int m = gw; m < L; m += NGW) ln_row(XF + (size_t)m * DM, AIN(I_LN1G) + l * DM, AIN(I_LN1B) + l * DM, XF + (size_t)m * DM, XN + (size_t)m * DM, F.lane); }
        SEAMK(P + 5);
        if (INL(6)) { PF(lv); bf16* const PROJ = (bf16*)(ws + WS_PROJ); (void)PROJ;
            pg8::Gemm g{XN, (const bf16*)(ws + WS_WUP + l * WUP_STRIDE), L, NUP, DM}; pg8::StaticOrder S; S.init(L, NUP, F.G, F.bid);
            pg8::EpiBf16<0> E{(bf16*)(ws + WS_UP), NUP, AIN(I_BUP) + (size_t)l * NUP, 0, 0, 1.f};
            pg8::gemm_phase<pg8::EpiBf16<0>, pg8::StaticOrder, PG8_ALIGN, PG8_SP2>(F.lds, g, S, E, F.tid);
        }
        SEAMK(P + 6);
        if (INL(7)) { PF(lv); bf16* const PROJ = (bf16*)(ws + WS_PROJ); (void)PROJ;
            const bf16* UP = (const bf16*)(ws + WS_UP); bf16* Gb = (bf16*)(ws + WS_G);
            const float* fw = AIN(I_FCW) + (size_t)l * 3 * DFF; const float* fb = AIN(I_FCB) + (size_t)l * DFF;
            constexpr int NCC = DFF / 8;
            for (int it = gtid; it < (L / 16) * NCC; it += NGT) {
                const int cc = it % NCC, tb = it / NCC, j0 = cc * 8, t0 = tb * 16;
                float w0[8], w1[8], w2[8], bb[8], pv[8], cv[8], nv[8];
#pragma unroll
                for (int h = 0; h < 2; ++h) { const f32x4 a = *(const f32x4*)(fw + j0 + 4 * h), b = *(const f32x4*)(fw + DFF + j0 + 4 * h), c = *(const f32x4*)(fw + 2 * DFF + j0 + 4 * h), d = *(const f32x4*)(fb + j0 + 4 * h);
#pragma unroll
                    for (int e = 0; e < 4; ++e) { w0[4 * h + e] = a[e]; w1[4 * h + e] = b[e]; w2[4 * h + e] = c[e]; bb[4 * h + e] = d[e]; } }
                { v4u r = (v4u){0u, 0u, 0u, 0u}; if (t0 > 0) r = *(const v4u*)(UP + (size_t)(t0 - 1) * NUP + j0);
                  pv[0] = bflo(r.x); pv[1] = bfhi(r.x); pv[2] = bflo(r.y); pv[3] = bfhi(r.y); pv[4] = bflo(r.z); pv[5] = bfhi(r.z); pv[6] = bflo(r.w); pv[7] = bfhi(r.w);
                  r = *(const v4u*)(UP + (size_t)t0 * NUP + j0);
                  cv[0] = bflo(r.x); cv[1] = bfhi(r.x); cv[2] = bflo(r.y); cv[3] = bfhi(r.y); cv[4] = bflo(r.z); cv[5] = bfhi(r.z); cv[6] = bflo(r.w); cv[7] = bfhi(r.w); }
                for (int tt = 0; tt < 16; ++tt) {
                    const int t = t0 + tt;
                    v4u r = (v4u){0u, 0u, 0u, 0u}; if (t + 1 < L) r = *(const v4u*)(UP + (size_t)(t + 1) * NUP + j0);
                    nv[0] = bflo(r.x); nv[1] = bfhi(r.x); nv[2] = bflo(r.y); nv[3] = bfhi(r.y); nv[4] = bflo(r.z); nv[5] = bfhi(r.z); nv[6] = bflo(r.w); nv[7] = bfhi(r.w);
                    const v4u vr = *(const v4u*)(UP + (size_t)t * NUP + DFF + j0);
                    const float vv[8] = {bflo(vr.x), bfhi(vr.x), bflo(vr.y), bfhi(vr.y), bflo(vr.z), bfhi(vr.z), bflo(vr.w), bfhi(vr.w)};
                    float o[8];
#pragma unroll
                    for (int e = 0; e < 8; ++e) { const float x = w0[e] * pv[e] + w1[e] * cv[e] + w2[e] * nv[e] + bb[e];
                        const float u2 = 1.5957691216057308f * (x + 0.044715f * x * x * x);
                        o[e] = x * __builtin_amdgcn_rcpf(1.0f + __expf(-u2)) * vv[e]; pv[e] = cv[e]; cv[e] = nv[e]; }
                    v4u w; w.x = pk2(o[0], o[1]); w.y = pk2(o[2], o[3]); w.z = pk2(o[4], o[5]); w.w = pk2(o[6], o[7]);
                    *(v4u*)(Gb + (size_t)t * DFF + j0) = w;
                }
            }
        }
        SEAMK(P + 7);
        if (INL(8)) { PF(lv); bf16* const PROJ = (bf16*)(ws + WS_PROJ); (void)PROJ;
            pg8::Gemm g{(const bf16*)(ws + WS_G), (const bf16*)(ws + WS_WDN + l * WDN_STRIDE), L, DM, DFF}; pg8::StaticOrder S; S.init(L, DM, F.G, F.bid);
            pg8::EpiResid E{XF, DM, AIN(I_BDN) + l * DM, ALPHA};
            pg8::gemm_phase<pg8::EpiResid, pg8::StaticOrder, PG8_ALIGN, PG8_SP2>(F.lds, g, S, E, F.tid);
        }
        SEAMK(P + 8);
        if (INL(9)) { PF(lv); bf16* const PROJ = (bf16*)(ws + WS_PROJ); (void)PROJ; for (int m = gw; m < L; m += NGW) ln_row(XF + (size_t)m * DM, AIN(I_LN2G) + l * DM, AIN(I_LN2B) + l * DM, XF + (size_t)m * DM, XN + (size_t)m * DM, F.lane); }
        if (lv + 1 < DEPTH) SEAMK(P + 9);
    }
#undef PF
#undef AIN
#undef INP
#undef INL
#undef SEAMK
}

extern "C" void kernel_launch(void* const* d_in, const int* in_sizes, int n_in, void* d_out, int out_size, void* d_ws, size_t ws_size, hipStream_t stream) {
    static int grid = 0;
    if (grid == 0) {
        if (n_in != 32 || in_sizes[0] != L * DM || out_size != L * DM || ws_size < WS_END) {
            fprintf(stderr, "kernel_launch: built for 32 inputs, x/out of %d floats, >= %zu bytes of workspace; got n_in %d, in0 %d, out %d, ws %zu; nothing launched\n", L * DM, (size_t)WS_END, n_in, n_in > 0 ? in_sizes[0] : -1, out_size, ws_size);
            grid = -1; return; }
        int dev = 0, cus = 0, per_cu = 0;
        if (hipGetDevice(&dev) != hipSuccess || hipDeviceGetAttribute(&cus, hipDeviceAttributeMultiprocessorCount, dev) != hipSuccess) { fprintf(stderr, "kernel_launch: device query failed\n"); grid = -1; return; }
        if (hipFuncSetAttribute((const void*)mk_fwd, hipFuncAttributeMaxDynamicSharedMemorySize, LDS_BYTES) != hipSuccess) { fprintf(stderr, "kernel_launch: hipFuncSetAttribute failed\n"); grid = -1; return; }
        if (hipOccupancyMaxActiveBlocksPerMultiprocessor(&per_cu, (const void*)mk_fwd, NTHR, LDS_BYTES) != hipSuccess || per_cu < 1)
            fprintf(stderr, "kernel_launch: note: occupancy query reports %d workgroups per CU\n", per_cu);
        (void)hipGetLastError();
        grid = cus;
    }
    if (grid < 0) return;
    if (hipMemsetAsync((char*)d_ws + WS_CTL, 0, CTL_ZERO_BYTES, stream) != hipSuccess) { fprintf(stderr, "kernel_launch: hipMemsetAsync failed\n"); return; }
    Args a{};
    for (int i = 0; i < 32; ++i) a.in[i] = (const float*)d_in[i];
    a.out = (float*)d_out; a.ws = (unsigned char*)d_ws;
#if MK_N_LAUNCHES == 1
    a.ph_lo = 0; a.ph_hi = NPHASES;
    hipLaunchKernelGGL(mk_fwd, dim3(grid), dim3(NTHR), LDS_BYTES, stream, a);
#else
    for (int p = 0; p < NPHASES; ++p) { a.ph_lo = p; a.ph_hi = p + 1; hipLaunchKernelGGL(mk_fwd, dim3(grid), dim3(NTHR), LDS_BYTES, stream, a); }
#endif
    const hipError_t le = hipPeekAtLastError();
    if (le != hipSuccess) fprintf(stderr, "kernel_launch: launch failed: %s\n", hipGetErrorName(le));
}
```

Baseline: 3.272 ms.

## Rework FFT with LDS twiddle tables and radix-16 passes, batch loads in several phases

Hyena FFT twiddles are moved from global memory into per-stage LDS tables. The LDS buffer gets an XOR swizzle, and most radix-4 passes are fused into radix-16 pair passes, so there are fewer barriers and LDS round trips. The filter MLP is vectorised over four positions at a time, and the short-conv, weight-transpose and FFN gate phases now batch their row loads up front instead of streaming them. It also adds REP_* repetition macros (default 1) for timing experiments and tweaks attention load addressing. The price is higher register pressure and LDS usage, plus a risk of numerical or indexing mistakes in the reworked FFT.

```diff
diff --git a/kernel.hip b/kernel.hip
--- a/kernel.hip
+++ b/kernel.hip
@@ -1,4 +1,3 @@
-#define MK_N_LAUNCHES 1
 #include <hip/hip_runtime.h>
 #include <hip/hip_bf16.h>
 #include <cstdio>
@@ -308,9 +307,10 @@
   for (int d0 = 0; d0 < 8; ++d0) qr[d0] = SQ::tobf(SQ::ld8(Qw + d0 * 16));
   const int sr = tid >> 4, sc = (tid & 15) * 8, vst0 = v_st(sr, sc), vst1 = v_st(32 + sr, sc);
   const int vb0 = (int)(uintptr_t)V_lds + v_rd_base(lane);
+  const unsigned loff0 = (unsigned)(sr * LDK + sc), loff1 = (unsigned)((32 + sr) * LDK + sc);
   struct { typename St::T vs0, vs1, ks0, ks1; } sr_[SDEPTH];
-#define SLOAD(i, k0) do { sr_[i].vs0 = St::ld8(&Vh[(long)((k0) + sr) * LDK + sc]); sr_[i].vs1 = St::ld8(&Vh[(long)((k0) + 32 + sr) * LDK + sc]); \
-    sr_[i].ks0 = St::ld8(&Kh[(long)((k0) + sr) * LDK + sc]); sr_[i].ks1 = St::ld8(&Kh[(long)((k0) + 32 + sr) * LDK + sc]); } while (0)
+#define SLOAD(i, k0) do { const bf16* vt_ = Vh + (size_t)(k0) * LDK; const bf16* kt_ = Kh + (size_t)(k0) * LDK;     \
+    sr_[i].vs0 = St::ld8(vt_ + loff0); sr_[i].vs1 = St::ld8(vt_ + loff1); sr_[i].ks0 = St::ld8(kt_ + loff0); sr_[i].ks1 = St::ld8(kt_ + loff1); } while (0)
 #define SWRITE(b, i) do { *(bf16x8*)((char*)V_lds + (b) * SHM_V + vst0) = St::tobf(sr_[i].vs0);          \
     *(bf16x8*)((char*)V_lds + (b) * SHM_V + vst1) = St::tobf(sr_[i].vs1); int kc = sc * 2;               \
     *(bf16x8*)((char*)K_lds + (b) * SHM_K + KSWZ(sr, kc)) = St::tobf(sr_[i].ks0);                       \
@@ -359,6 +359,36 @@
 }
 }
 
+#ifndef REP_P0
+#define REP_P0 1
+#endif
+#ifndef REP_P0B
+#define REP_P0B 1
+#endif
+#ifndef REP_BAR
+#define REP_BAR 1
+#endif
+#ifndef REP_P2H
+#define REP_P2H 1
+#endif
+#ifndef REP_G1
+#define REP_G1 1
+#endif
+#ifndef REP_ATT
+#define REP_ATT 1
+#endif
+#ifndef REP_CONV
+#define REP_CONV 1
+#endif
+#ifndef REP_P4
+#define REP_P4 1
+#endif
+#ifndef REP_G7
+#define REP_G7 1
+#endif
+#ifndef REP_P8
+#define REP_P8 1
+#endif
 #ifndef MK_N_LAUNCHES
 #define MK_N_LAUNCHES 1
 #endif
@@ -385,7 +415,11 @@
 static_assert(WS_WIN + 2 * WIN_STRIDE <= WS_WOUT && WS_WOUT + 2 * WOUT_STRIDE <= WS_WUP && WS_WUP + 2 * WUP_STRIDE <= WS_WDN && WS_WDN + 2 * WDN_STRIDE <= WS_KAB, "weights map");
 static_assert((size_t)L * DIN * 2 <= 72 * MiB && (size_t)L * NUP * 2 <= 172 * MiB && (size_t)L * DFF * 2 <= 86 * MiB, "scratch map");
 constexpr int CW_BAR = 4096;
-constexpr int RING_BYTES = 131072, EXTRA_OFF = 131072, LDSCTL_OFF = 131072 + 8192, MISC_OFF = LDSCTL_OFF + 320, LDS_BYTES = 147456;
+constexpr int RING_BYTES = 131072, EXTRA_OFF = 131072;
+constexpr int TWT_OFF = EXTRA_OFF + 2048;
+constexpr int TW12 = 0, TW10 = 2050, TW8 = TW10 + 1024, TW6 = TW8 + 256, TW4 = TW6 + 64, TW2 = TW4 + 16, TW_END = TW2 + 4;
+constexpr int LDSCTL_OFF = (TWT_OFF + TW_END * 8 + 63) / 64 * 64, MISC_OFF = LDSCTL_OFF + 320, LDS_BYTES = LDSCTL_OFF + 512;
+static_assert(LDS_BYTES <= 163840, "LDS");
 
 #define GAS __attribute__((address_space(1)))
 #define LAS __attribute__((address_space(3)))
@@ -439,7 +473,7 @@
     asm volatile("s_waitcnt vmcnt(0)" ::: "memory");
     __syncthreads();
     if (threadIdx.x == 0) {
-        unsigned* bar = b.bar;
+        unsigned* bar = b.bar; asm volatile("" : "+s"(bar));
         __builtin_amdgcn_s_waitcnt(0);
         unsigned nloc = b.st[0], nx = b.st[1];
         if (nloc == 0u) { xcd_barrier_complete(bar, b.x, nloc, nx); b.st[0] = nloc; b.st[1] = nx; }
@@ -488,8 +522,11 @@
 
 __device__ __forceinline__ void p0_transpose_item(const float* W, int K, int N, bf16* WT, LAS float* scr, int item, int lane) {
     const int nblk = N / 32, kb = item / nblk, nb = item % nblk, k0 = 64 * kb, n0 = 32 * nb;
-#pragma unroll 8
-    for (int i = 0; i < 32; ++i) { const int kk = 2 * i + (lane >> 5); scr[kk * 33 + (lane & 31)] = W[(size_t)(k0 + kk) * N + n0 + (lane & 31)]; }
+    float v[32]; const float* src = W + (size_t)(k0 + (lane >> 5)) * N + n0 + (lane & 31);
+#pragma unroll
+    for (int i = 0; i < 32; ++i) v[i] = src[(size_t)(2 * i) * N];
+#pragma unroll
+    for (int i = 0; i < 32; ++i) scr[(2 * i + (lane >> 5)) * 33 + (lane & 31)] = v[i];
     LDS_WAIT(); asm volatile("" ::: "memory");
     const int c = lane & 7;
 #pragma unroll
@@ -515,87 +552,134 @@
 
 __device__ __forceinline__ f2 cmul(f2 a, f2 b) { return (f2){a.x * b.x - a.y * b.y, a.x * b.y + a.y * b.x}; }
 __device__ __forceinline__ int rev4(int p) { const unsigned x = __brev((unsigned)p) >> 18; return (int)(((x & 0x1555u) << 1) | ((x >> 1) & 0x1555u)); }
-template <int LQ> __device__ __forceinline__ void fft_pass_fwd(LAS f2* X, const f2* TW, int tid) {
-    constexpr int q = 1 << LQ, n = 4 * q, tws = NFFT / n;
-#pragma unroll 2
+__device__ __forceinline__ int fsw(int i) { return i ^ (((i >> 5) & 15) | (((i >> 8) & 1) << 4)); }
+__device__ __forceinline__ void fft_tables(LAS unsigned char* lds, const f2* TWg, int tid) {
+    LAS f2* T = (LAS f2*)(lds + TWT_OFF);
+    for (int i = tid; i <= 2048; i += NTHR) T[TW12 + i] = TWg[i];
+    for (int i = tid; i < 1024; i += NTHR) T[TW10 + i] = TWg[i * 4];
+    if (tid < 256) T[TW8 + tid] = TWg[tid * 16];
+    if (tid < 64) T[TW6 + tid] = TWg[tid * 64];
+    if (tid < 16) T[TW4 + tid] = TWg[tid * 256];
+    if (tid < 4) T[TW2 + tid] = TWg[tid * 1024];
+    __syncthreads();
+}
+template <int LQ> __device__ __forceinline__ f2 fft_tw(const LAS f2* T, int j) {
+    if (LQ == 12) { const bool lo = j <= 2048; const f2 t = T[TW12 + (lo ? j : 4096 - j)]; return lo ? t : (f2){-t.y, -t.x}; }
+    constexpr int off = LQ == 10 ? TW10 : LQ == 8 ? TW8 : LQ == 6 ? TW6 : LQ == 4 ? TW4 : TW2;
+    return T[off + j];
+}
+template <int LQ, bool INV> __device__ __forceinline__ void fft_pass(LAS f2* X, const LAS f2* T, int tid) {
+    constexpr int q = 1 << LQ, n = 4 * q;
+#pragma unroll 4
     for (int i = 0; i < 8; ++i) {
         const int b = tid + NTHR * i, blk = b >> LQ, j = b & (q - 1), base = blk * n + j;
-        const f2 a0 = X[base], a1 = X[base + q], a2 = X[base + 2 * q], a3 = X[base + 3 * q];
-        const f2 t0 = a0 + a2, t1 = a0 - a2, t2 = a1 + a3, d = a1 - a3; const f2 t3 = (f2){d.y, -d.x};
-        f2 y0 = t0 + t2, y1 = t1 + t3, y2 = t0 - t2, y3 = t1 - t3;
-        if (LQ > 0) { const f2 w1 = TW[j * tws], w2 = cmul(w1, w1), w3 = cmul(w2, w1); y1 = cmul(y1, w1); y2 = cmul(y2, w2); y3 = cmul(y3, w3); }
-        X[base] = y0; X[base + q] = y1; X[base + 2 * q] = y2; X[base + 3 * q] = y3;
-    }
-    __syncthreads();
-}
-template <int LQ> __device__ __forceinline__ void fft_pass_inv(LAS f2* X, const f2* TW, int tid) {
-    constexpr int q = 1 << LQ, n = 4 * q, tws = NFFT / n;
-#pragma unroll 2
-    for (int i = 0; i < 8; ++i) {
-        const int b = tid + NTHR * i, blk = b >> LQ, j = b & (q - 1), base = blk * n + j;
-        f2 u0 = X[base], u1 = X[base + q], u2 = X[base + 2 * q], u3 = X[base + 3 * q];
-        if (LQ > 0) { f2 w1 = TW[j * tws]; w1.y = -w1.y; const f2 w2 = cmul(w1, w1), w3 = cmul(w2, w1); u1 = cmul(u1, w1); u2 = cmul(u2, w2); u3 = cmul(u3, w3); }
-        const f2 t0 = u0 + u2, t1 = u0 - u2, t2 = u1 + u3, d = u1 - u3; const f2 t3 = (f2){-d.y, d.x};
-        X[base] = t0 + t2; X[base + q] = t1 + t3; X[base + 2 * q] = t0 - t2; X[base + 3 * q] = t1 - t3;
-    }
-    __syncthreads();
-}
-__device__ __forceinline__ void fft_fwd(LAS f2* X, const f2* TW, int tid) {
-    fft_pass_fwd<12>(X, TW, tid); fft_pass_fwd<10>(X, TW, tid); fft_pass_fwd<8>(X, TW, tid); fft_pass_fwd<6>(X, TW, tid);
-    fft_pass_fwd<4>(X, TW, tid); fft_pass_fwd<2>(X, TW, tid); fft_pass_fwd<0>(X, TW, tid);
-}
-__device__ __forceinline__ void fft_inv(LAS f2* X, const f2* TW, int tid) {
-    fft_pass_inv<0>(X, TW, tid); fft_pass_inv<2>(X, TW, tid); fft_pass_inv<4>(X, TW, tid); fft_pass_inv<6>(X, TW, tid);
-    fft_pass_inv<8>(X, TW, tid); fft_pass_inv<10>(X, TW, tid); fft_pass_inv<12>(X, TW, tid);
+        const int i0 = fsw(base), i1 = fsw(base + q), i2 = fsw(base + 2 * q), i3 = fsw(base + 3 * q);
+        f2 a0 = X[i0], a1 = X[i1], a2 = X[i2], a3 = X[i3];
+        if (!INV) {
+            const f2 t0 = a0 + a2, t1 = a0 - a2, t2 = a1 + a3, d = a1 - a3; const f2 t3 = (f2){d.y, -d.x};
+            f2 y0 = t0 + t2, y1 = t1 + t3, y2 = t0 - t2, y3 = t1 - t3;
+            if (LQ > 0) { const f2 w1 = fft_tw<LQ>(T, j), w2 = cmul(w1, w1), w3 = cmul(w2, w1); y1 = cmul(y1, w1); y2 = cmul(y2, w2); y3 = cmul(y3, w3); }
+            X[i0] = y0; X[i1] = y1; X[i2] = y2; X[i3] = y3;
+        } else {
+            if (LQ > 0) { f2 w1 = fft_tw<LQ>(T, j); w1.y = -w1.y; const f2 w2 = cmul(w1, w1), w3 = cmul(w2, w1); a1 = cmul(a1, w1); a2 = cmul(a2, w2); a3 = cmul(a3, w3); }
+            const f2 t0 = a0 + a2, t1 = a0 - a2, t2 = a1 + a3, d = a1 - a3; const f2 t3 = (f2){-d.y, d.x};
+            X[i0] = t0 + t2; X[i1] = t1 + t3; X[i2] = t0 - t2; X[i3] = t1 - t3;
+        }
+    }
+    __syncthreads();
+}
+__device__ __forceinline__ void r4_dif(f2& a0, f2& a1, f2& a2, f2& a3, const f2 w1, const bool tw) {
+    const f2 t0 = a0 + a2, t1 = a0 - a2, t2 = a1 + a3, d = a1 - a3; const f2 t3 = (f2){d.y, -d.x};
+    a0 = t0 + t2; a1 = t1 + t3; a2 = t0 - t2; a3 = t1 - t3;
+    if (tw) { const f2 w2 = cmul(w1, w1), w3 = cmul(w2, w1); a1 = cmul(a1, w1); a2 = cmul(a2, w2); a3 = cmul(a3, w3); }
+}
+__device__ __forceinline__ void r4_dit(f2& a0, f2& a1, f2& a2, f2& a3, const f2 w1  , const bool tw) {
+    if (tw) { const f2 w2 = cmul(w1, w1), w3 = cmul(w2, w1); a1 = cmul(a1, w1); a2 = cmul(a2, w2); a3 = cmul(a3, w3); }
+    const f2 t0 = a0 + a2, t1 = a0 - a2, t2 = a1 + a3, d = a1 - a3; const f2 t3 = (f2){-d.y, d.x};
+    a0 = t0 + t2; a1 = t1 + t3; a2 = t0 - t2; a3 = t1 - t3;
+}
+template <int LQ, bool INV> __device__ __forceinline__ void fft_pair(LAS f2* X, const LAS f2* T, int tid) {
+    constexpr int q = 1 << LQ, n16 = 16 * q;
+#pragma unroll 1
+    for (int i = 0; i < 2; ++i) {
+        const int b = tid + NTHR * i, blk = b >> LQ, j = b & (q - 1), base = blk * n16 + j;
+        f2 e[16]; int ix[16];
+#pragma unroll
+        for (int r = 0; r < 16; ++r) { ix[r] = fsw(base + r * q); e[r] = X[ix[r]]; }
+        if (!INV) {
+#pragma unroll
+            for (int c = 0; c < 4; ++c) r4_dif(e[c], e[c + 4], e[c + 8], e[c + 12], fft_tw<LQ + 2>(T, c * q + j), true);
+            f2 wB = (f2){1.f, 0.f}; if (LQ > 0) wB = fft_tw<(LQ > 0 ? LQ : 2)>(T, j);
+#pragma unroll
+            for (int m = 0; m < 4; ++m) r4_dif(e[4 * m], e[4 * m + 1], e[4 * m + 2], e[4 * m + 3], wB, LQ > 0);
+        } else {
+            f2 wB = (f2){1.f, 0.f}; if (LQ > 0) { wB = fft_tw<(LQ > 0 ? LQ : 2)>(T, j); wB.y = -wB.y; }
+#pragma unroll
+            for (int m = 0; m < 4; ++m) r4_dit(e[4 * m], e[4 * m + 1], e[4 * m + 2], e[4 * m + 3], wB, LQ > 0);
+#pragma unroll
+            for (int c = 0; c < 4; ++c) { f2 wA = fft_tw<LQ + 2>(T, c * q + j); wA.y = -wA.y; r4_dit(e[c], e[c + 4], e[c + 8], e[c + 12], wA, true); }
+        }
+#pragma unroll
+        for (int r = 0; r < 16; ++r) X[ix[r]] = e[r];
+    }
+    __syncthreads();
+}
+__device__ __forceinline__ void fft_fwd(LAS f2* X, const LAS f2* T, int tid) {
+    fft_pass<12, false>(X, T, tid); fft_pair<8, false>(X, T, tid); fft_pair<4, false>(X, T, tid); fft_pair<0, false>(X, T, tid);
+}
+__device__ __forceinline__ void fft_inv(LAS f2* X, const LAS f2* T, int tid) {
+    fft_pair<0, true>(X, T, tid); fft_pair<4, true>(X, T, tid); fft_pair<8, true>(X, T, tid); fft_pass<12, true>(X, T, tid);
 }
 __device__ __forceinline__ int pw_freq(int wave, int i, int lane) { return ((lane & 31) << 8) | ((wave * 16 + i) << 1) | (lane >> 5); }
 
 struct FiltIn { const float* w3; const float* b3; const float* decay; };
 __device__ __forceinline__ void kab_unit(const Frame& F, const FiltIn fi, int l, int pr) {
     LAS f2* X = (LAS f2*)F.lds;
+    const LAS f2* T = (const LAS f2*)(F.lds + TWT_OFF);
     LAS float* wsub = (LAS float*)(F.lds + EXTRA_OFF);
     LAS float* red = (LAS float*)(F.lds + EXTRA_OFF + 1024);
-    const f2* TW = (const f2*)(F.ws + WS_TWID);
     const float* hid = (const float*)(F.ws + WS_HID2) + (size_t)l * L * 64;
     const int c0 = 2 * pr, tid = F.tid;
     if (tid < 256) { const int j = tid >> 2, q = tid & 3; wsub[tid] = fi.w3[((size_t)l * 64 + j) * 2048 + (q >> 1) * 1024 + c0 + (q & 1)]; }
     float b3v[4], dec[4];
 #pragma unroll
-    for (int q = 0; q < 4; ++q) { b3v[q] = fi.b3[l * 2048 + (q >> 1) * 1024 + c0 + (q & 1)]; dec[q] = fabsf(fi.decay[(l * 2 + (q >> 1)) * 1024 + c0 + (q & 1)]); }
+    for (int q = 0; q < 4; ++q) { b3v[q] = fi.b3[l * 2048 + (q >> 1) * 1024 + c0 + (q & 1)]; dec[q] = fabsf(fi.decay[(l * 2 + (q >> 1)) * 1024 + c0 + (q & 1)]) * (1.0f / (float)(L - 1)); }
     __syncthreads();
     float sa = 0.f, sb = 0.f;
 #pragma unroll 1
-    for (int i = 0; i < 16; ++i) {
-        const int t = tid + NTHR * i; const f32x4* row = (const f32x4*)(hid + (size_t)t * 64);
-        float a0 = b3v[0], a1 = b3v[1], a2 = b3v[2], a3 = b3v[3];
-#pragma unroll 4
-        for (int j4 = 0; j4 < 16; ++j4) { const f32x4 h = row[j4];
-#pragma unroll
-            for (int e = 0; e < 4; ++e) { const f32x4 w = *(const LAS f32x4*)(wsub + (4 * j4 + e) * 4); a0 += h[e] * w.x; a1 += h[e] * w.y; a2 += h[e] * w.z; a3 += h[e] * w.w; } }
-        const float tl = (float)t * (1.0f / (float)(L - 1));
-        a0 *= expf(-tl * dec[0]); a1 *= expf(-tl * dec[1]); a2 *= expf(-tl * dec[2]); a3 *= expf(-tl * dec[3]);
-        sa += fabsf(a0) + fabsf(a2); sb += fabsf(a1) + fabsf(a3);
-        X[t] = (f2){a0, a1};
-        if (t >= 1) X[NFFT - t] = (f2){a2, a3};
+    for (int i = 0; i < 4; ++i) {
+        const int t4 = tid + NTHR * i; const f32x4* col = (const f32x4*)hid + t4;
+        f32x4 a0 = (f32x4){b3v[0], b3v[0], b3v[0], b3v[0]}, a1 = (f32x4){b3v[1], b3v[1], b3v[1], b3v[1]}, a2 = (f32x4){b3v[2], b3v[2], b3v[2], b3v[2]}, a3 = (f32x4){b3v[3], b3v[3], b3v[3], b3v[3]};
+#pragma unroll 8
+        for (int j = 0; j < 64; ++j) { const f32x4 h = col[(size_t)j * (L / 4)]; const f32x4 w = *(const LAS f32x4*)(wsub + j * 4); a0 += h * w.x; a1 += h * w.y; a2 += h * w.z; a3 += h * w.w; }
+#pragma unroll
+        for (int e = 0; e < 4; ++e) {
+            const int t = 4 * t4 + e; const float tf = (float)t;
+            const float v0 = a0[e] * __expf(-tf * dec[0]), v1 = a1[e] * __expf(-tf * dec[1]), v2 = a2[e] * __expf(-tf * dec[2]), v3 = a3[e] * __expf(-tf * dec[3]);
+            sa += fabsf(v0) + fabsf(v2); sb += fabsf(v1) + fabsf(v3);
+            X[fsw(t)] = (f2){v0, v1};
+            if (t >= 1) X[fsw(NFFT - t)] = (f2){v2, v3};
+        }
     }
     sa = block_sum(sa, red, F.wave, F.lane); sb = block_sum(sb, red, F.wave, F.lane);
     const float ka = 1.0f / (sa * (float)NFFT), kb = 1.0f / (sb * (float)NFFT);
 #pragma unroll 2
-    for (int i = 0; i < 16; ++i) {
-        const int t = tid + NTHR * i;
-        f2 v = X[t]; v.x *= ka; v.y *= kb; X[t] = v;
-        if (t >= 1) { f2 w = X[NFFT - t]; w.x *= ka; w.y *= kb; X[NFFT - t] = w; }
-    }
-    if (tid == 0) X[L] = (f2){0.f, 0.f};
-    __syncthreads();
-    fft_fwd(X, TW, tid);
+    for (int i = 0; i < 4; ++i) {
+#pragma unroll
+        for (int e = 0; e < 4; ++e) { const int t = 4 * (tid + NTHR * i) + e;
+            const int p = fsw(t); f2 v = X[p]; v.x *= ka; v.y *= kb; X[p] = v;
+            if (t >= 1) { const int p2 = fsw(NFFT - t); f2 w = X[p2]; w.x *= ka; w.y *= kb; X[p2] = w; } }
+    }
+    if (tid == 0) X[fsw(L)] = (f2){0.f, 0.f};
+    __syncthreads();
+    fft_fwd(X, T, tid);
     f32x4* KAB = (f32x4*)(F.ws + WS_KAB + (size_t)l * KAB_STRIDE) + (size_t)pr * 8192;
 #pragma unroll 2
     for (int i = 0; i < 16; ++i) {
         const int k = pw_freq(F.wave, i, F.lane), idx = (i * 8 + F.wave) * 64 + F.lane;
         f32x4 o;
-        if (k == 0) { const f2 k0 = X[0], kh = X[rev4(NFFT / 2)]; o = (f32x4){k0.x, kh.x, k0.y, kh.y}; }
-        else { const f2 K1 = X[rev4(k)], K2 = X[rev4(NFFT - k)];
+        if (k == 0) { const f2 k0 = X[fsw(0)], kh = X[fsw(rev4(NFFT / 2))]; o = (f32x4){k0.x, kh.x, k0.y, kh.y}; }
+        else { const f2 K1 = X[fsw(rev4(k))], K2 = X[fsw(rev4(NFFT - k))];
             o = (f32x4){0.5f * (K1.x + K2.x), 0.5f * (K1.y - K2.y), 0.5f * (K1.y + K2.y), -0.5f * (K1.x - K2.x)}; }
         KAB[idx] = o;
     }
@@ -604,30 +688,30 @@
 
 __device__ __forceinline__ void conv_unit(const Frame& F, const float* skip, int l, int pr) {
     LAS f2* X = (LAS f2*)F.lds;
-    const f2* TW = (const f2*)(F.ws + WS_TWID);
+    const LAS f2* T = (const LAS f2*)(F.lds + TWT_OFF);
     const int c0 = 2 * pr, tid = F.tid;
     const float* za = (const float*)(F.ws + WS_ZT) + (size_t)c0 * L; const float* zb = za + L;
 #pragma unroll 4
-    for (int i = 0; i < 16; ++i) { const int t = tid + NTHR * i; X[t] = (f2){za[t], zb[t]}; X[L + t] = (f2){0.f, 0.f}; }
-    __syncthreads();
-    fft_fwd(X, TW, tid);
+    for (int i = 0; i < 16; ++i) { const int t = tid + NTHR * i; X[fsw(t)] = (f2){za[t], zb[t]}; X[fsw(L + t)] = (f2){0.f, 0.f}; }
+    __syncthreads();
+    fft_fwd(X, T, tid);
     const f32x4* KAB = (const f32x4*)(F.ws + WS_KAB + (size_t)l * KAB_STRIDE) + (size_t)pr * 8192;
 #pragma unroll 2
     for (int i = 0; i < 16; ++i) {
         const int k = pw_freq(F.wave, i, F.lane), idx = (i * 8 + F.wave) * 64 + F.lane;
         const f32x4 kv = KAB[idx];
-        if (k == 0) { const int ph = rev4(NFFT / 2); const f2 x0 = X[0], xh = X[ph]; X[0] = (f2){x0.x * kv.x, x0.y * kv.z}; X[ph] = (f2){xh.x * kv.y, xh.y * kv.w}; }
-        else { const int p = rev4(k), pp = rev4(NFFT - k); const f2 X1 = X[p], X2 = X[pp];
+        if (k == 0) { const int p0 = fsw(0), ph = fsw(rev4(NFFT / 2)); const f2 x0 = X[p0], xh = X[ph]; X[p0] = (f2){x0.x * kv.x, x0.y * kv.z}; X[ph] = (f2){xh.x * kv.y, xh.y * kv.w}; }
+        else { const int p = fsw(rev4(k)), pp = fsw(rev4(NFFT - k)); const f2 X1 = X[p], X2 = X[pp];
             const f2 A = (f2){0.5f * (X1.x + X2.x), 0.5f * (X1.y - X2.y)}, B = (f2){0.5f * (X1.y + X2.y), -0.5f * (X1.x - X2.x)};
             const f2 P = cmul(A, (f2){kv.x, kv.y}), Q = cmul(B, (f2){kv.z, kv.w});
             X[p] = (f2){P.x - Q.y, P.y + Q.x}; X[pp] = (f2){P.x + Q.y, Q.x - P.y}; }
     }
     __syncthreads();
-    fft_inv(X, TW, tid);
+    fft_inv(X, T, tid);
     const float ska = skip[l * HWD + c0], skb = skip[l * HWD + c0 + 1];
     float* ya = (float*)(F.ws + WS_YT) + (size_t)c0 * L; float* yb = ya + L;
 #pragma unroll 4
-    for (int i = 0; i < 16; ++i) { const int t = tid + NTHR * i; const f2 y = X[t]; ya[t] = y.x + ska * za[t]; yb[t] = y.y + skb * zb[t]; }
+    for (int i = 0; i < 16; ++i) { const int t = tid + NTHR * i; const f2 y = X[fsw(t)]; ya[t] = y.x + ska * za[t]; yb[t] = y.y + skb * zb[t]; }
     __syncthreads();
 }
 
@@ -644,6 +728,7 @@
     XcdBarrier bar; bar.bar = (unsigned*)(ws0 + WS_CTL) + CW_BAR; bar.x = 0; bar.st = nullptr;
     if (MK_N_LAUNCHES == 1) bar = xcd_barrier_post((unsigned*)(ws0 + WS_CTL) + CW_BAR, MISCp + 8);
     const int lo = args.ph_lo, hi = args.ph_hi;
+    const int wave0 = __builtin_amdgcn_readfirstlane(threadIdx.x >> 6);
 #ifdef DBG_ONLY
 #define INP(k) ((k) == DBG_ONLY && lo <= (k) && (k) < hi)
 #define INL(o) ((o) + 2 == DBG_ONLY && lo <= P + (o) && P + (o) < hi)
@@ -651,16 +736,17 @@
 #define INP(k) (lo <= (k) && (k) < hi)
 #define INL(o) (lo <= P + (o) && P + (o) < hi)
 #endif
-#define SEAMK(k) do { if (lo <= (k) && (k) + 1 < hi) xcd_barrier(bar); } while (0)
+#define SEAMK(k) do { if (lo <= (k) && (k) + 1 < hi) { for (int rb_ = 0; rb_ < REP_BAR; ++rb_) xcd_barrier(bar); } } while (0)
 #define KAS __attribute__((address_space(4)))
-#define PF(LV) int tid_ = threadIdx.x, l_ = (LV), bid_ = blockIdx.x; const KAS unsigned char* ka_ = (const KAS unsigned char*)__builtin_amdgcn_kernarg_segment_ptr(); \
-    asm volatile("" : "+v"(tid_), "+s"(l_), "+s"(bid_), "+s"(ka_)); \
+#define PF(LV) int tid_, l_ = (LV), bid_ = blockIdx.x; const KAS unsigned char* ka_ = (const KAS unsigned char*)__builtin_amdgcn_kernarg_segment_ptr(); \
+    asm volatile("v_mbcnt_lo_u32_b32 %0, -1, 0\n\tv_mbcnt_hi_u32_b32 %0, -1, %0" : "=v"(tid_)); asm volatile("" : "+s"(l_), "+s"(bid_), "+s"(ka_)); tid_ += wave0 * 64; \
     unsigned char* const ws = *(unsigned char* const KAS*)(ka_ + 264); float* const XF = *(float* const KAS*)(ka_ + 256); bf16* const XN = (bf16*)(ws + WS_XN); \
     Frame F; F.lds = (LAS unsigned char*)lds; F.MISC = MISCp; F.tid = tid_; F.lane = tid_ & 63; F.wave = __builtin_amdgcn_readfirstlane(tid_ >> 6); F.G = gridDim.x; F.bid = bid_; F.ws = ws; \
     const int l = l_; const int gw = F.bid * NWAVES + F.wave, NGW = F.G * NWAVES, gtid = F.bid * NTHR + F.tid, NGT = F.G * NTHR; (void)l; (void)gw; (void)NGW; (void)gtid; (void)NGT; (void)XF; (void)XN;
 #define AIN(i) (*(const float* const KAS*)(ka_ + 8 * (i)))
 
     if (INP(0)) { PF(0);
+      for (int rep = 0; rep < REP_P0; ++rep) {
         LAS float* scr = (LAS float*)(F.lds + F.wave * 16384);
         constexpr int I_IN = (DM / 64) * (DIN / 32), I_OUT = (DM / 64) * (DM / 32), I_UP = (DM / 64) * (NUP / 32), I_DN = (DFF / 64) * (DM / 32), I_LAYER = I_IN + I_OUT + I_UP + I_DN;
         for (int it = gw; it < DEPTH * I_LAYER; it += NGW) {
@@ -671,14 +757,14 @@
             p0_transpose_item(AIN(I_WDN) + (size_t)l * DFF * DM, DFF, DM, (bf16*)(ws + WS_WDN + l * WDN_STRIDE), scr, r, F.lane);
         }
         for (int m = gw; m < L; m += NGW) ln_row(AIN(I_X) + (size_t)m * DM, AIN(I_LNIN_G), AIN(I_LNIN_B), XF + (size_t)m * DM, XN + (size_t)m * DM, F.lane);
-        for (int k = gtid; k < NFFT; k += NGT) { double s, c; sincospi(2.0 * (double)k / (double)NFFT, &s, &c); ((f2*)(ws + WS_TWID))[k] = (f2){(float)c, (float)(-s)}; }
-        for (int e = gtid; e < 128 * 32; e += NGT) { const int p = e >> 5, i = e & 31; const double th = pow(10000.0, -(double)i / 32.0), ang = (double)p * th; ((f2*)(ws + WS_ROPE))[e] = (f2){(float)cos(ang), (float)sin(ang)}; }
+        for (int k = gtid; k < NFFT; k += NGT) { float s, c; sincospif((float)k * (2.0f / (float)NFFT), &s, &c); ((f2*)(ws + WS_TWID))[k] = (f2){c, -s}; }
+        for (int e = gtid; e < 128 * 32; e += NGT) { const int p = e >> 5, i = e & 31; const float th = exp2f((float)i * (-13.287712379549449f / 32.0f)), ang = (float)p * th; float sn, cs; sincosf(ang, &sn, &cs); ((f2*)(ws + WS_ROPE))[e] = (f2){cs, sn}; }
         for (int it = gw; it < DEPTH * L; it += NGW) {
             const int l = it / L, t = it % L, lane = F.lane;
             const float* w1 = AIN(I_FW1) + l * 33 * 64; const float* w2 = AIN(I_FW2) + l * 64 * 64;
-            const double wt = 6.283185307179586476925 * (double)t / (double)L, fb = 1e-4 + (double)(lane & 15) * ((15.0 - 1e-4) / 15.0);
-            double sn, cs; sincos(fb * wt, &sn, &cs);
-            const float cz = (float)cs, sz = (float)(-sn);
+            const float fb = 1e-4f + (float)(lane & 15) * ((15.0f - 1e-4f) / 15.0f);
+            float sn, cs; sincospif(fb * ((float)t * (2.0f / (float)L)), &sn, &cs);
+            const float cz = cs, sz = -sn;
             float a = AIN(I_FB1)[l * 64 + lane] + ((float)t * (1.0f / (float)(L - 1))) * w1[lane];
 #pragma unroll
             for (int i = 0; i < 16; ++i) a += __shfl(cz, i) * w1[(1 + i) * 64 + lane];
@@ -688,78 +774,87 @@
             float a2 = AIN(I_FB2)[l * 64 + lane];
 #pragma unroll 8
             for (int i = 0; i < 64; ++i) a2 += __shfl(h1, i) * w2[i * 64 + lane];
-            ((float*)(ws + WS_HID2))[((size_t)l * L + t) * 64 + lane] = sinf(AIN(I_FF2)[l * 64 + lane] * a2);
-        }
+            ((float*)(ws + WS_HID2))[((size_t)l * 64 + lane) * L + t] = sinf(AIN(I_FF2)[l * 64 + lane] * a2);
+        }
+      }
     }
     SEAMK(0);
     if (INP(1)) { PF(0);
         const FiltIn fi{AIN(I_FW3), AIN(I_FB3), AIN(I_DECAY)};
-        for (int u = F.bid; u < DEPTH * 512; u += F.G) kab_unit(F, fi, u >> 9, u & 511);
+        fft_tables(F.lds, (const f2*)(ws + WS_TWID), F.tid);
+        for (int rep = 0; rep < REP_P0B; ++rep) for (int u = F.bid; u < DEPTH * 512; u += F.G) kab_unit(F, fi, u >> 9, u & 511);
     }
     SEAMK(1);
 
     for (int lv = 0; lv < DEPTH; ++lv) {
         const int P = 2 + 10 * lv;
-        if (INL(0)) { PF(lv); bf16* const PROJ = (bf16*)(ws + WS_PROJ); (void)PROJ;
+        if (INL(0)) { for (int rep = 0; rep < REP_G1; ++rep) { PF(lv); bf16* const PROJ = (bf16*)(ws + WS_PROJ);
             pg8::Gemm g{XN, (const bf16*)(ws + WS_WIN + l * WIN_STRIDE), L, DIN, DM}; pg8::StaticOrder S; S.init(L, DIN, F.G, F.bid);
             pg8::EpiBf16<0> E{PROJ, DIN, nullptr, 0, 0, 1.f};
             pg8::gemm_phase<pg8::EpiBf16<0>, pg8::StaticOrder, PG8_ALIGN, PG8_SP2>(F.lds, g, S, E, F.tid);
-        }
+        } }
         SEAMK(P + 0);
         if (INL(1)) { PF(lv); bf16* const PROJ = (bf16*)(ws + WS_PROJ); (void)PROJ;
             const f2* ROPE = (const f2*)(ws + WS_ROPE);
             const float* qg = AIN(I_QG) + l * 128; const float* kg = AIN(I_KG) + l * 128;
-            for (int it = gw; it < L * 160 / 64; it += NGW) {
-                const int g = it * 64 + F.lane, t = g / 160, cc = g % 160, head = cc >> 4, sub = cc & 15;
-                bf16* p = PROJ + (size_t)t * DIN + cc * 8;
-                const v4u raw = *(const v4u*)p;
-                float v[8] = {bflo(raw.x), bfhi(raw.x), bflo(raw.y), bfhi(raw.y), bflo(raw.z), bfhi(raw.z), bflo(raw.w), bfhi(raw.w)};
-                float ss = 0.f;
-#pragma unroll
-                for (int e = 0; e < 8; ++e) ss += v[e] * v[e];
-                ss += __shfl_xor(ss, 1); ss += __shfl_xor(ss, 2); ss += __shfl_xor(ss, 4); ss += __shfl_xor(ss, 8);
-                const float rinv = 1.0f / sqrtf(ss * (1.0f / 128.0f) + RMS_EPS);
-                const float* gp = (head < 8 ? qg : kg) + sub * 8;
-                const int pos = (sub < 8) ? (t >> 6) : (t & 63), sub8 = sub & 7;
-                const f2* rp = ROPE + pos * 32 + (sub8 & 3) * 8;
-                float o[8];
-#pragma unroll
-                for (int e = 0; e < 8; ++e) v[e] = v[e] * rinv * gp[e];
-#pragma unroll
-                for (int e = 0; e < 8; ++e) { const float pv = __shfl_xor(v[e], 4); const f2 cs = rp[e]; o[e] = (sub8 < 4) ? (v[e] * cs.x - pv * cs.y) : (v[e] * cs.x + pv * cs.y); }
-                v4u w; w.x = pk2(o[0], o[1]); w.y = pk2(o[2], o[3]); w.z = pk2(o[4], o[5]); w.w = pk2(o[6], o[7]);
-                *(v4u*)p = w;
+            for (int it0 = gw; it0 < L * 160 / 64; it0 += 2 * NGW) {
+                v4u raw[2]; bf16* pp[2]; int tk[2], subk[2], headk[2];
+#pragma unroll
+                for (int h = 0; h < 2; ++h) { const int it = it0 + h * NGW; const int g = it * 64 + F.lane; tk[h] = g / 160; const int cc = g % 160; headk[h] = cc >> 4; subk[h] = cc & 15;
+                    pp[h] = PROJ + (size_t)tk[h] * DIN + cc * 8; raw[h] = (v4u){0u, 0u, 0u, 0u}; if (it < L * 160 / 64) raw[h] = *(const v4u*)pp[h]; }
+#pragma unroll
+                for (int h = 0; h < 2; ++h) {
+                    const int it = it0 + h * NGW, t = tk[h], sub = subk[h], head = headk[h];
+                    float v[8] = {bflo(raw[h].x), bfhi(raw[h].x), bflo(raw[h].y), bfhi(raw[h].y), bflo(raw[h].z), bfhi(raw[h].z), bflo(raw[h].w), bfhi(raw[h].w)};
+                    float ss = 0.f;
+#pragma unroll
+                    for (int e = 0; e < 8; ++e) ss += v[e] * v[e];
+                    ss += __shfl_xor(ss, 1); ss += __shfl_xor(ss, 2); ss += __shfl_xor(ss, 4); ss += __shfl_xor(ss, 8);
+                    const float rinv = 1.0f / sqrtf(ss * (1.0f / 128.0f) + RMS_EPS);
+                    const float* gp = (head < 8 ? qg : kg) + sub * 8;
+                    const int pos = (sub < 8) ? (t >> 6) : (t & 63), sub8 = sub & 7;
+                    const f2* rp = ROPE + pos * 32 + (sub8 & 3) * 8;
+                    float o[8];
+#pragma unroll
+                    for (int e = 0; e < 8; ++e) v[e] = v[e] * rinv * gp[e];
+#pragma unroll
+                    for (int e = 0; e < 8; ++e) { const float pv = __shfl_xor(v[e], 4); const f2 cs = rp[e]; o[e] = (sub8 < 4) ? (v[e] * cs.x - pv * cs.y) : (v[e] * cs.x + pv * cs.y); }
+                    v4u w; w.x = pk2(o[0], o[1]); w.y = pk2(o[2], o[3]); w.z = pk2(o[4], o[5]); w.w = pk2(o[6], o[7]);
+                    if (it < L * 160 / 64) *(v4u*)pp[h] = w;
+                }
             }
-            LAS float* scr = (LAS float*)(F.lds + F.wave * 16384);
+            LAS float* scr = (LAS float*)(F.lds + F.wave * 16640);
             const float* cw = AIN(I_HCW) + (size_t)l * 3 * 3072; const float* cb = AIN(I_HCB) + (size_t)l * 3072;
             bf16* X0 = (bf16*)(ws + WS_X0); float* ZT = (float*)(ws + WS_ZT);
-            for (int it = gw; it < (L / 32) * (HWD / 64); it += NGW) {
-                const int tb = it / (HWD / 64), cbk = it % (HWD / 64), t0 = tb * 32, c = cbk * 64 + F.lane;
-                float w0[3], w1[3], w2[3], bb[3], um[3], uc[3], un[3];
-#pragma unroll
-                for (int gI = 0; gI < 3; ++gI) { const int col = gI * 1024 + c; w0[gI] = cw[col]; w1[gI] = cw[3072 + col]; w2[gI] = cw[2 * 3072 + col]; bb[gI] = cb[col];
-                    const bf16* up = PROJ + C_HY + col;
-                    um[gI] = (t0 > 0) ? bf1(up[(size_t)(t0 - 1) * DIN]) : 0.f; uc[gI] = bf1(up[(size_t)t0 * DIN]); }
+            for (int rep = 0; rep < REP_P2H; ++rep) for (int it = gw; it < (L / 32) * (HWD / 128); it += NGW) {
+                const int tb = it / (HWD / 128), cbk = it % (HWD / 128), t0 = tb * 32, c = cbk * 128 + 2 * F.lane;
+                unsigned u[3][34];
+#pragma unroll
+                for (int gI = 0; gI < 3; ++gI) { const bf16* up = PROJ + C_HY + gI * 1024 + c;
+#pragma unroll
+                    for (int r = 0; r < 34; ++r) { const int t = t0 - 1 + r; u[gI][r] = (t >= 0 && t < L) ? *(const unsigned*)(up + (size_t)t * DIN) : 0u; } }
+                f2 w0[3], w1[3], w2[3], bb[3];
+#pragma unroll
+                for (int gI = 0; gI < 3; ++gI) { const int col = gI * 1024 + c; w0[gI] = *(const f2*)(cw + col); w1[gI] = *(const f2*)(cw + 3072 + col); w2[gI] = *(const f2*)(cw + 2 * 3072 + col); bb[gI] = *(const f2*)(cb + col); }
+#pragma unroll
                 for (int tt = 0; tt < 32; ++tt) {
-                    const int t = t0 + tt;
-                    float r[3];
-#pragma unroll
-                    for (int gI = 0; gI < 3; ++gI) { const bf16* up = PROJ + C_HY + gI * 1024 + c;
-                        un[gI] = (t + 1 < L) ? bf1(up[(size_t)(t + 1) * DIN]) : 0.f;
-                        r[gI] = w0[gI] * um[gI] + w1[gI] * uc[gI] + w2[gI] * un[gI] + bb[gI]; um[gI] = uc[gI]; uc[gI] = un[gI]; }
-                    X0[(size_t)t * HWD + c] = (bf16)f2bf(r[0]);
-                    scr[tt * 65 + F.lane] = r[1] * r[2];
+                    f2 r[3];
+#pragma unroll
+                    for (int gI = 0; gI < 3; ++gI) { const unsigned a = u[gI][tt], m = u[gI][tt + 1], n = u[gI][tt + 2];
+                        r[gI] = w0[gI] * (f2){bflo(a), bfhi(a)} + w1[gI] * (f2){bflo(m), bfhi(m)} + w2[gI] * (f2){bflo(n), bfhi(n)} + bb[gI]; }
+                    *(unsigned*)(X0 + (size_t)(t0 + tt) * HWD + c) = pk2(r[0].x, r[0].y);
+                    scr[tt * 129 + 2 * F.lane] = r[1].x * r[2].x; scr[tt * 129 + 2 * F.lane + 1] = r[1].y * r[2].y;
                 }
                 LDS_WAIT(); asm volatile("" ::: "memory");
-#pragma unroll 4
-                for (int i = 0; i < 32; ++i) { const int cl = 2 * i + (F.lane >> 5), tt = F.lane & 31; ZT[(size_t)(cbk * 64 + cl) * L + t0 + tt] = scr[tt * 65 + cl]; }
+#pragma unroll 8
+                for (int i = 0; i < 64; ++i) { const int cl = 2 * i + (F.lane >> 5), tt = F.lane & 31; ZT[(size_t)(cbk * 128 + cl) * L + t0 + tt] = scr[tt * 129 + cl]; }
                 LDS_WAIT(); asm volatile("" ::: "memory");
             }
         }
         SEAMK(P + 1);
         if (INL(2)) { PF(lv); bf16* const PROJ = (bf16*)(ws + WS_PROJ); (void)PROJ;
 #ifndef DBG_NOATT
-            for (int u = F.bid; u < 256; u += F.G) {
+            for (int rep = 0; rep < REP_ATT; ++rep) for (int u = F.bid; u < 256; u += F.G) {
                 const int x = u & 7, qb = u >> 3, kvh = x >> 2, hq = x;
                 const att::bf16* Q = (const att::bf16*)PROJ + (size_t)(qb * 256) * DIN + hq * 128;
                 const att::bf16* Kp = (const att::bf16*)PROJ + C_K + kvh * 128;
@@ -770,7 +865,10 @@
             }
 #endif
 #ifndef DBG_NOCONV
-            for (int u = F.bid; u < 512; u += F.G) conv_unit(F, AIN(I_SKIP), l, u);
+          { PF(lv);
+            fft_tables(F.lds, (const f2*)(ws + WS_TWID), F.tid);
+            for (int rep = 0; rep < REP_CONV; ++rep) for (int u = F.bid; u < 512; u += F.G) conv_unit(F, AIN(I_SKIP), l, u);
+          }
 #endif
         }
         SEAMK(P + 2);
@@ -779,7 +877,7 @@
             const float* YT = (const float*)(ws + WS_YT); const float* AO = (const float*)(ws + WS_AO); const bf16* X0 = (const bf16*)(ws + WS_X0);
             bf16* MIXA = (bf16*)(ws + WS_MIXA);
             const float* ag = AIN(I_AOG) + l * AW; const float* hg = AIN(I_HOG) + l * HWD;
-            for (int it = F.bid; it < L / 16; it += F.G) {
+            for (int rep = 0; rep < REP_P4; ++rep) for (int it = F.bid; it < L / 16; it += F.G) {
                 const int t0 = it * 16;
 #pragma unroll
                 for (int h = 0; h < 2; ++h) { const int c = F.tid + NTHR * h; const f32x4* src = (const f32x4*)(YT + (size_t)c * L + t0);
@@ -817,40 +915,42 @@
         SEAMK(P + 4);
         if (INL(5)) { PF(lv); bf16* const PROJ = (bf16*)(ws + WS_PROJ); (void)PROJ; for (int m = gw; m < L; m += NGW) ln_row(XF + (size_t)m * DM, AIN(I_LN1G) + l * DM, AIN(I_LN1B) + l * DM, XF + (size_t)m * DM, XN + (size_t)m * DM, F.lane); }
         SEAMK(P + 5);
-        if (INL(6)) { PF(lv); bf16* const PROJ = (bf16*)(ws + WS_PROJ); (void)PROJ;
+        if (INL(6)) { for (int rep = 0; rep < REP_G7; ++rep) { PF(lv);
             pg8::Gemm g{XN, (const bf16*)(ws + WS_WUP + l * WUP_STRIDE), L, NUP, DM}; pg8::StaticOrder S; S.init(L, NUP, F.G, F.bid);
             pg8::EpiBf16<0> E{(bf16*)(ws + WS_UP), NUP, AIN(I_BUP) + (size_t)l * NUP, 0, 0, 1.f};
             pg8::gemm_phase<pg8::EpiBf16<0>, pg8::StaticOrder, PG8_ALIGN, PG8_SP2>(F.lds, g, S, E, F.tid);
-        }
+        } }
         SEAMK(P + 6);
         if (INL(7)) { PF(lv); bf16* const PROJ = (bf16*)(ws + WS_PROJ); (void)PROJ;
             const bf16* UP = (const bf16*)(ws + WS_UP); bf16* Gb = (bf16*)(ws + WS_G);
             const float* fw = AIN(I_FCW) + (size_t)l * 3 * DFF; const float* fb = AIN(I_FCB) + (size_t)l * DFF;
-            constexpr int NCC = DFF / 8;
-            for (int it = gtid; it < (L / 16) * NCC; it += NGT) {
-                const int cc = it % NCC, tb = it / NCC, j0 = cc * 8, t0 = tb * 16;
-                float w0[8], w1[8], w2[8], bb[8], pv[8], cv[8], nv[8];
+            constexpr int NCC = DFF / 8, RB = 8;
+            for (int rep = 0; rep < REP_P8; ++rep) for (int it = gtid; it < (L / RB) * NCC; it += NGT) {
+                const int cc = it % NCC, tb = it / NCC, j0 = cc * 8, t0 = tb * RB;
+                v4u gr[RB + 2], vr[RB];
+#pragma unroll
+                for (int r = 0; r < RB + 2; ++r) { const int t = t0 - 1 + r; gr[r] = (v4u){0u, 0u, 0u, 0u}; if (t >= 0 && t < L) gr[r] = *(const v4u*)(UP + (size_t)t * NUP + j0); }
+#pragma unroll
+                for (int r = 0; r < RB; ++r) vr[r] = *(const v4u*)(UP + (size_t)(t0 + r) * NUP + DFF + j0);
+                float w0[8], w1[8], w2[8], bb[8];
 #pragma unroll
                 for (int h = 0; h < 2; ++h) { const f32x4 a = *(const f32x4*)(fw + j0 + 4 * h), b = *(const f32x4*)(fw + DFF + j0 + 4 * h), c = *(const f32x4*)(fw + 2 * DFF + j0 + 4 * h), d = *(const f32x4*)(fb + j0 + 4 * h);
 #pragma unroll
                     for (int e = 0; e < 4; ++e) { w0[4 * h + e] = a[e]; w1[4 * h + e] = b[e]; w2[4 * h + e] = c[e]; bb[4 * h + e] = d[e]; } }
-                { v4u r = (v4u){0u, 0u, 0u, 0u}; if (t0 > 0) r = *(const v4u*)(UP + (size_t)(t0 - 1) * NUP + j0);
-                  pv[0] = bflo(r.x); pv[1] = bfhi(r.x); pv[2] = bflo(r.y); pv[3] = bfhi(r.y); pv[4] = bflo(r.z); pv[5] = bfhi(r.z); pv[6] = bflo(r.w); pv[7] = bfhi(r.w);
-                  r = *(const v4u*)(UP + (size_t)t0 * NUP + j0);
-                  cv[0] = bflo(r.x); cv[1] = bfhi(r.x); cv[2] = bflo(r.y); cv[3] = bfhi(r.y); cv[4] = bflo(r.z); cv[5] = bfhi(r.z); cv[6] = bflo(r.w); cv[7] = bfhi(r.w); }
-                for (int tt = 0; tt < 16; ++tt) {
-                    const int t = t0 + tt;
-                    v4u r = (v4u){0u, 0u, 0u, 0u}; if (t + 1 < L) r = *(const v4u*)(UP + (size_t)(t + 1) * NUP + j0);
-                    nv[0] = bflo(r.x); nv[1] = bfhi(r.x); nv[2] = bflo(r.y); nv[3] = bfhi(r.y); nv[4] = bflo(r.z); nv[5] = bfhi(r.z); nv[6] = bflo(r.w); nv[7] = bfhi(r.w);
-                    const v4u vr = *(const v4u*)(UP + (size_t)t * NUP + DFF + j0);
-                    const float vv[8] = {bflo(vr.x), bfhi(vr.x), bflo(vr.y), bfhi(vr.y), bflo(vr.z), bfhi(vr.z), bflo(vr.w), bfhi(vr.w)};
+#pragma unroll
+                for (int tt = 0; tt < RB; ++tt) {
+                    const v4u p = gr[tt], c = gr[tt + 1], n = gr[tt + 2], vv = vr[tt];
+                    const float pv[8] = {bflo(p.x), bfhi(p.x), bflo(p.y), bfhi(p.y), bflo(p.z), bfhi(p.z), bflo(p.w), bfhi(p.w)};
+                    const float cv[8] = {bflo(c.x), bfhi(c.x), bflo(c.y), bfhi(c.y), bflo(c.z), bfhi(c.z), bflo(c.w), bfhi(c.w)};
+                    const float nv[8] = {bflo(n.x), bfhi(n.x), bflo(n.y), bfhi(n.y), bflo(n.z), bfhi(n.z), bflo(n.w), bfhi(n.w)};
+                    const float vl[8] = {bflo(vv.x), bfhi(vv.x), bflo(vv.y), bfhi(vv.y), bflo(vv.z), bfhi(vv.z), bflo(vv.w), bfhi(vv.w)};
                     float o[8];
 #pragma unroll
                     for (int e = 0; e < 8; ++e) { const float x = w0[e] * pv[e] + w1[e] * cv[e] + w2[e] * nv[e] + bb[e];
                         const float u2 = 1.5957691216057308f * (x + 0.044715f * x * x * x);
-                        o[e] = x * __builtin_amdgcn_rcpf(1.0f + __expf(-u2)) * vv[e]; pv[e] = cv[e]; cv[e] = nv[e]; }
+                        o[e] = x * __builtin_amdgcn_rcpf(1.0f + __expf(-u2)) * vl[e]; }
                     v4u w; w.x = pk2(o[0], o[1]); w.y = pk2(o[2], o[3]); w.z = pk2(o[4], o[5]); w.w = pk2(o[6], o[7]);
-                    *(v4u*)(Gb + (size_t)t * DFF + j0) = w;
+                    *(v4u*)(Gb + (size_t)(t0 + tt) * DFF + j0) = w;
                 }
             }
         }
```

After: 3.001 ms. -8.3%, faster.
